# Optimization experiments

Measured on AMD Instinct MI355X. Metric: run time of the kernel, lower is better.

Reference implementation:

```python
"""One inference step of a hybrid causal decoder trunk: DEPTH interleaved layers, two request groups, one set of weights.

Layer i (mixer = i mod 3, DeepNorm post-norm, alpha = (2*DEPTH)**0.25, macaron channel mixer):
  x <- LN(alpha*x + 0.5*SwiGLU_1(x))
  x <- LN(alpha*x + Mixer_{i mod 3}(x))
  x <- LN(alpha*x + 0.5*SwiGLU_2(x))
Mixer 0 (layers 0, 3): dilated sliding-window attention, 3 head groups with (window, dilation) =
  (128,1), (512,4), (2048,16); each query reads itself and the keys at distances d, 2d, ... <= window
  (129 keys per group); partial rotary (first quarter of head dims, theta 500000); the groups' outputs
  for head slot h are merged with weights proportional to their softmax denominators.
Mixer 1 (layer 1): gated DeltaNet (short causal conv on q/k/v, L2-normed q/k, per-head decay, delta rule, gated RMSNorm).
Mixer 2 (layer 2): Mamba-2 SSD (grouped B/C, causal conv on x/B/C, SiLU gate, grouped gated RMSNorm).

Inputs:
  x_prompt (BATCH, SEQ, D_MODEL), positions 0..SEQ-1 (fresh sequences, zero initial state)
  x_sample (DEC_BATCH, DEC_SEQ, D_MODEL), positions PAST_LEN..PAST_LEN+DEC_SEQ-1
  cache_a_kv_w{128,512,2048}: (N_A_LAYERS, DEC_BATCH, min(W, PAST_LEN), 2, A_HEADS, A_HEAD_DIM)
      rotated keys [.., 0] and values [.., 1] of the last min(W, PAST_LEN) positions, oldest first
  state_b_ssm  (N_B_LAYERS, DEC_BATCH, B_V_HEADS, B_HEAD_DIM, B_HEAD_DIM)   delta-rule matrix (key x value)
  state_b_conv (N_B_LAYERS, DEC_BATCH, B_CONV-1, B_CONV_DIM)                last pre-conv q/k/v rows
  state_c_ssm  (N_C_LAYERS, DEC_BATCH, C_HEADS, C_HEAD_DIM, C_D_STATE)      SSD state
  state_c_conv (N_C_LAYERS, DEC_BATCH, C_CONV-1, C_CONV_DIM)                last pre-conv x/B/C rows
Returns the tuple
  (y_prompt (BATCH, SEQ, D_MODEL), y_sample (DEC_BATCH, DEC_SEQ, D_MODEL),
   a128_p (N_A_LAYERS, BATCH, min(128,SEQ), 2, A_HEADS, A_HEAD_DIM), a128_s (N_A_LAYERS, DEC_BATCH, min(128,PAST_LEN), 2, A_HEADS, A_HEAD_DIM),
   a512_p, a512_s, a2048_p, a2048_s  (same layout with W = 512, 2048),
   b_ssm_p (N_B_LAYERS, BATCH, ...), b_ssm_s (N_B_LAYERS, DEC_BATCH, ...),
   b_conv_p, b_conv_s, c_ssm_p, c_ssm_s, c_conv_p, c_conv_s)  each in the layout of its state input.
"""
import math
import jax
import jax.numpy as jnp
from jax import lax

D_MODEL = 2048
BATCH = 2
SEQ = 4096
DEPTH = 4
DEC_BATCH = 8
DEC_SEQ = 4
PAST_LEN = 16384

N_MIXERS = 3
N_A_LAYERS = (DEPTH + 2) // 3
N_B_LAYERS = (DEPTH + 1) // 3
N_C_LAYERS = DEPTH // 3
DN_ALPHA = (2.0 * DEPTH) ** 0.25
DN_BETA = (8.0 * DEPTH) ** -0.25
LN_EPS = 1e-5
RMS_EPS = 1e-6
D_FF = 5632
CHUNK = 64

A_WINDOWS = (128, 512, 2048)
A_DILATIONS = (1, 4, 16)
A_GROUPS = 3
A_HEADS = 8
A_HEAD_DIM = 128
A_ROT_DIM = A_HEAD_DIM // 4
A_SPAN = 128
A_BLOCK = 128
ROPE_THETA = 500000.0
A_QKV = 3 * A_GROUPS * A_HEADS * A_HEAD_DIM

B_QK_HEADS = 16
B_V_HEADS = 32
B_HEAD_DIM = 128
B_CONV = 4
B_KEY_DIM = B_QK_HEADS * B_HEAD_DIM
B_VAL_DIM = B_V_HEADS * B_HEAD_DIM
B_CONV_DIM = 2 * B_KEY_DIM + B_VAL_DIM
B_IN = B_CONV_DIM + B_VAL_DIM + 2 * B_V_HEADS

C_D_INNER = 2 * D_MODEL
C_HEAD_DIM = 64
C_HEADS = C_D_INNER // C_HEAD_DIM
C_GROUPS = 8
C_D_STATE = 128
C_CONV = 4
C_CONV_DIM = C_D_INNER + 2 * C_GROUPS * C_D_STATE
C_IN = C_D_INNER + C_CONV_DIM + C_HEADS


F32 = jnp.float32


def layer_norm(x, g, b):
    xf = x.astype(F32)
    mu = jnp.mean(xf, -1, keepdims=True)
    xc = xf - mu
    var = jnp.mean(xc * xc, -1, keepdims=True)
    return (xc * lax.rsqrt(var + LN_EPS) * g.astype(F32) + b.astype(F32)).astype(x.dtype)


def post_norm(x, f, g, b):
    return layer_norm(DN_ALPHA * x + f, g, b)


def swiglu(x, w_gu, w_down):
    gate, up = jnp.split(x @ w_gu, 2, axis=-1)
    return (jax.nn.silu(gate) * up) @ w_down


def causal_conv(u, prev, w):
    K = w.shape[0]
    T = u.shape[1]
    full = jnp.concatenate([prev.astype(u.dtype), u], axis=1)
    out = full[:, 0:T] * w[0]
    for j in range(1, K):
        out = out + full[:, j:j + T] * w[j]
    return out, full[:, T:]


def _pad_time(t, tp):
    return jnp.pad(t, [(0, 0), (0, tp - t.shape[1])] + [(0, 0)] * (t.ndim - 2))


def _chunk(t, c):
    bn, tp = t.shape[:2]
    return jnp.moveaxis(t.reshape(bn, tp // c, c, *t.shape[2:]), 1, 0)


def rope_partial(x, pos):
    half = A_ROT_DIM // 2
    inv_freq = ROPE_THETA ** (-jnp.arange(half, dtype=F32) / half)
    ang = pos.astype(F32)[:, None] * inv_freq[None, :]
    cos = jnp.cos(ang)[:, None, :]
    sin = jnp.sin(ang)[:, None, :]
    xr = x[..., :A_ROT_DIM].astype(F32)
    x1, x2 = xr[..., :half], xr[..., half:]
    rot = jnp.concatenate([x1 * cos - x2 * sin, x2 * cos + x1 * sin], -1).astype(x.dtype)
    return jnp.concatenate([rot, x[..., A_ROT_DIM:]], -1)


def a_project(x, pos, w_qkv):
    bn, t, _ = x.shape
    qkv = (x @ w_qkv).reshape(bn, t, 3, A_GROUPS * A_HEADS, A_HEAD_DIM)
    q = rope_partial(qkv[:, :, 0], pos)
    k = rope_partial(qkv[:, :, 1], pos)
    v = qkv[:, :, 2]
    split = lambda z: z.reshape(bn, t, A_GROUPS, A_HEADS, A_HEAD_DIM)
    return split(q), split(k), split(v)


def _attend(s, mask):
    s = jnp.where(mask, s, -jnp.inf)
    m = jnp.max(s, -1, keepdims=True)
    p = jnp.exp(s - m)
    l = jnp.sum(p, -1, keepdims=True)
    return p / l, (m + jnp.log(l))[..., 0]


def dilated_group_prompt(q, k, v, dil):
    bn, t, h, dh = q.shape
    period = dil * A_BLOCK
    tp = -(-t // period) * period
    L = tp // dil
    nb = L // A_BLOCK

    def by_stride(z):
        z = _pad_time(z, tp).reshape(bn, L, dil, h, dh).transpose(0, 2, 1, 3, 4)
        return z.reshape(bn, dil, nb, A_BLOCK, h, dh)

    def with_prev(z):
        prev = jnp.pad(z, ((0, 0), (0, 0), (1, 0), (0, 0), (0, 0), (0, 0)))[:, :, :-1]
        return jnp.concatenate([prev, z], axis=3)

    qb = by_stride(q)
    kk = with_prev(by_stride(k))
    vv = with_prev(by_stride(v))
    s = jnp.einsum('brnqhd,brnkhd->brnhqk', qb, kk, preferred_element_type=F32) * (A_HEAD_DIM ** -0.5)
    qi = jnp.arange(A_BLOCK)[:, None]
    ki = jnp.arange(2 * A_BLOCK)[None, :]
    dist = A_BLOCK + qi - ki
    band = (dist >= 0) & (dist <= A_SPAN)
    has_prev = (jnp.arange(nb) > 0)[:, None, None] | (ki >= A_BLOCK)[None]
    mask = (band[None] & has_prev)[:, None]
    p, lse = _attend(s, mask)
    o = jnp.einsum('brnhqk,brnkhd->brnqhd', p, vv.astype(F32))
    o = o.reshape(bn, dil, L, h, dh).transpose(0, 2, 1, 3, 4).reshape(bn, tp, h, dh)[:, :t]
    lse = lse.transpose(0, 1, 2, 4, 3).reshape(bn, dil, L, h).transpose(0, 2, 1, 3).reshape(bn, tp, h)[:, :t]
    return o, lse


def dilated_group_sample(q, k_all, v_all, dil):
    t = q.shape[1]
    wb = k_all.shape[1] - t
    idx = wb + jnp.arange(t)[:, None] - dil * jnp.arange(A_SPAN + 1)[None, :]
    valid = idx >= 0
    idx = jnp.maximum(idx, 0)
    kg = k_all[:, idx]
    vg = v_all[:, idx]
    s = jnp.einsum('bthd,btkhd->bhtk', q, kg, preferred_element_type=F32) * (A_HEAD_DIM ** -0.5)
    p, lse = _attend(s, valid[None, None])
    o = jnp.einsum('bhtk,btkhd->bthd', p, vg.astype(F32))
    return o, lse.transpose(0, 2, 1)


def a_merge(outs, lses, w_o, dtype):
    o = jnp.stack(outs)
    wts = jax.nn.softmax(jnp.stack(lses), axis=0)
    o = jnp.einsum('gbthd,gbth->bthd', o, wts)
    bn, t = o.shape[:2]
    return o.reshape(bn, t, A_HEADS * A_HEAD_DIM).astype(dtype) @ w_o


def mixer_a_prompt(x, w_qkv, w_o):
    t = x.shape[1]
    q, k, v = a_project(x, jnp.arange(t), w_qkv)
    outs, lses, rows = [], [], []
    for g in range(A_GROUPS):
        o, lse = dilated_group_prompt(q[:, :, g], k[:, :, g], v[:, :, g], A_DILATIONS[g])
        outs.append(o)
        lses.append(lse)
        keep = min(A_WINDOWS[g], t)
        rows.append(jnp.stack([k[:, t - keep:, g], v[:, t - keep:, g]], axis=2))
    return a_merge(outs, lses, w_o, x.dtype), rows


def mixer_a_sample(x, bufs, w_qkv, w_o):
    t = x.shape[1]
    q, k, v = a_project(x, PAST_LEN + jnp.arange(t), w_qkv)
    outs, lses, rows = [], [], []
    for g in range(A_GROUPS):
        buf = bufs[g]
        wb = buf.shape[1]
        k_all = jnp.concatenate([buf[:, :, 0], k[:, :, g].astype(buf.dtype)], axis=1)
        v_all = jnp.concatenate([buf[:, :, 1], v[:, :, g].astype(buf.dtype)], axis=1)
        o, lse = dilated_group_sample(q[:, :, g], k_all, v_all, A_DILATIONS[g])
        outs.append(o)
        lses.append(lse)
        rows.append(jnp.stack([k_all, v_all], axis=2)[:, t:t + wb])
    return a_merge(outs, lses, w_o, x.dtype), rows


def l2norm(z):
    zf = z.astype(F32)
    return zf * lax.rsqrt(jnp.sum(zf * zf, -1, keepdims=True) + 1e-6)


def gated_delta_chunked(q, k, v, g, beta, s0):
    bn, t, h, dk = q.shape
    c = min(CHUNK, t)
    tp = -(-t // c) * c
    q = q * dk ** -0.5
    xs = [_chunk(_pad_time(z, tp), c) for z in (q, k, v, g, beta)]
    xs[3] = jnp.cumsum(xs[3], axis=2)
    ii = jnp.arange(c)[:, None]
    jj = jnp.arange(c)[None, :]
    incl = ii >= jj
    strict = ii > jj
    eye = jnp.eye(c, dtype=F32)

    def step(S, inp):
        q_c, k_c, v_c, g_c, b_c = inp
        gh = g_c.transpose(0, 2, 1)
        decay = jnp.exp(jnp.where(incl, gh[..., :, None] - gh[..., None, :], -jnp.inf))
        kb = k_c * b_c[..., None]
        lmat = jnp.where(strict, jnp.einsum('bihd,bjhd->bhij', kb, k_c) * decay, 0.0)
        rhs = jnp.concatenate([v_c * b_c[..., None], kb * jnp.exp(g_c)[..., None]], -1).transpose(0, 2, 1, 3)
        sol = lax.linalg.triangular_solve(lmat + eye, rhs, left_side=True, lower=True, unit_diagonal=True)
        dv = v_c.shape[-1]
        u, w = sol[..., :dv], sol[..., dv:]
        v_new = u - jnp.einsum('bhcd,bhde->bhce', w, S)
        qk = jnp.where(incl, jnp.einsum('bihd,bjhd->bhij', q_c, k_c) * decay, 0.0)
        o = (jnp.einsum('bihd,bhde->bihe', q_c * jnp.exp(g_c)[..., None], S)
             + jnp.einsum('bhij,bhje->bihe', qk, v_new))
        k_dec = k_c * jnp.exp(g_c[:, -1:] - g_c)[..., None]
        S = S * jnp.exp(gh[..., -1])[..., None, None] + jnp.einsum('bchd,bhce->bhde', k_dec, v_new)
        return S, o

    S, o = lax.scan(step, s0, tuple(xs))
    o = jnp.moveaxis(o, 0, 1).reshape(bn, tp, h, -1)[:, :t]
    return o, S


def mixer_b(x, s0, conv0, w_in, conv_w, a_log, dt_bias, norm_w, w_out):
    bn, t, _ = x.shape
    qkv, z, b_raw, a_raw = jnp.split(x @ w_in, [B_CONV_DIM, B_CONV_DIM + B_VAL_DIM,
                                                B_CONV_DIM + B_VAL_DIM + B_V_HEADS], axis=-1)
    qkv, conv_new = causal_conv(qkv, conv0, conv_w)
    qkv = jax.nn.silu(qkv)
    q, k, v = jnp.split(qkv, [B_KEY_DIM, 2 * B_KEY_DIM], axis=-1)
    rep = B_V_HEADS // B_QK_HEADS
    q = jnp.repeat(l2norm(q.reshape(bn, t, B_QK_HEADS, B_HEAD_DIM)), rep, axis=2)
    k = jnp.repeat(l2norm(k.reshape(bn, t, B_QK_HEADS, B_HEAD_DIM)), rep, axis=2)
    v = v.reshape(bn, t, B_V_HEADS, B_HEAD_DIM).astype(F32)
    beta = jax.nn.sigmoid(b_raw.astype(F32))
    g = -jnp.exp(a_log.astype(F32)) * jax.nn.softplus(a_raw.astype(F32) + dt_bias.astype(F32))
    o, s_new = gated_delta_chunked(q, k, v, g, beta, s0.astype(F32))
    o = o * lax.rsqrt(jnp.mean(o * o, -1, keepdims=True) + RMS_EPS) * norm_w.astype(F32)
    o = o * jax.nn.silu(z.reshape(bn, t, B_V_HEADS, B_HEAD_DIM).astype(F32))
    y = o.reshape(bn, t, B_VAL_DIM).astype(x.dtype) @ w_out
    return y, s_new, conv_new


def ssd_chunked(x, dt, a, bm, cm, h0):
    bn, t = x.shape[:2]
    c = min(CHUNK, t)
    tp = -(-t // c) * c
    la = dt * a
    xs = [_chunk(_pad_time(z, tp), c) for z in (x, dt, la, bm, cm)]
    xs[2] = jnp.cumsum(xs[2], axis=2)
    tri = (jnp.arange(c)[:, None] >= jnp.arange(c)[None, :])[None, :, :, None, None]

    def step(h, inp):
        x_c, dt_c, acs, b_c, c_c = inp
        decay = jnp.exp(jnp.where(tri, acs[:, :, None] - acs[:, None, :], -jnp.inf))
        cb = jnp.einsum('bign,bjgn->bijg', c_c, b_c)
        y = jnp.einsum('bijg,bijgh,bjghp->bighp', cb, decay, dt_c[..., None] * x_c)
        y = y + jnp.einsum('bign,bghpn->bighp', c_c, h) * jnp.exp(acs)[..., None]
        w_end = jnp.exp(acs[:, -1:] - acs) * dt_c
        h = (h * jnp.exp(acs[:, -1])[..., None, None]
             + jnp.einsum('bjgn,bjghp->bghpn', b_c, w_end[..., None] * x_c))
        return h, y

    h, y = lax.scan(step, h0, tuple(xs))
    y = jnp.moveaxis(y, 0, 1).reshape(bn, tp, *x.shape[2:])[:, :t]
    return y, h


def mixer_c(x, h0, conv0, w_in, conv_w, conv_b, dt_bias, a_log, d_skip, norm_w, w_out):
    bn, t, _ = x.shape
    hg = C_HEADS // C_GROUPS
    z, xbc, dt = jnp.split(x @ w_in, [C_D_INNER, C_D_INNER + C_CONV_DIM], axis=-1)
    xbc, conv_new = causal_conv(xbc, conv0, conv_w)
    xbc = jax.nn.silu(xbc + conv_b)
    xs, bm, cm = jnp.split(xbc, [C_D_INNER, C_D_INNER + C_GROUPS * C_D_STATE], axis=-1)
    xs = xs.reshape(bn, t, C_GROUPS, hg, C_HEAD_DIM).astype(F32)
    bm = bm.reshape(bn, t, C_GROUPS, C_D_STATE).astype(F32)
    cm = cm.reshape(bn, t, C_GROUPS, C_D_STATE).astype(F32)
    dt = jax.nn.softplus(dt.astype(F32) + dt_bias.astype(F32)).reshape(bn, t, C_GROUPS, hg)
    a = -jnp.exp(a_log.astype(F32)).reshape(C_GROUPS, hg)
    h0 = h0.astype(F32).reshape(bn, C_GROUPS, hg, C_HEAD_DIM, C_D_STATE)
    y, h_new = ssd_chunked(xs, dt, a, bm, cm, h0)
    y = y + d_skip.astype(F32).reshape(C_GROUPS, hg)[..., None] * xs
    y = y.reshape(bn, t, C_D_INNER) * jax.nn.silu(z.astype(F32))
    yg = y.reshape(bn, t, C_GROUPS, C_D_INNER // C_GROUPS)
    yg = yg * lax.rsqrt(jnp.mean(yg * yg, -1, keepdims=True) + RMS_EPS)
    y = yg.reshape(bn, t, C_D_INNER) * norm_w.astype(F32)
    out = y.astype(x.dtype) @ w_out
    return out, h_new.reshape(bn, C_HEADS, C_HEAD_DIM, C_D_STATE), conv_new


def setup_inputs(seed: int = 0) -> dict:
    key = jax.random.key(seed)
    ks = list(jax.random.split(key, 40))

    def nrm(shape, scale):
        return scale * jax.random.normal(ks.pop(), shape, F32)

    def dt_bias(shape):
        u = jax.random.uniform(ks.pop(), shape, F32)
        dt = jnp.exp(u * (math.log(0.1) - math.log(0.001)) + math.log(0.001))
        return dt + jnp.log(-jnp.expm1(-dt))

    def a_log(shape):
        return jnp.log(jax.random.uniform(ks.pop(), shape, F32, 1.0, 16.0))

    d = D_MODEL
    inp = {}
    inp['x_prompt'] = nrm((BATCH, SEQ, d), 1.0)
    inp['x_sample'] = nrm((DEC_BATCH, DEC_SEQ, d), 1.0)
    for w in A_WINDOWS:
        inp['cache_a_kv_w%d' % w] = nrm((N_A_LAYERS, DEC_BATCH, min(w, PAST_LEN), 2, A_HEADS, A_HEAD_DIM), 1.0)
    inp['state_b_ssm'] = nrm((N_B_LAYERS, DEC_BATCH, B_V_HEADS, B_HEAD_DIM, B_HEAD_DIM), 0.1)
    inp['state_b_conv'] = nrm((N_B_LAYERS, DEC_BATCH, B_CONV - 1, B_CONV_DIM), 1.0)
    inp['state_c_ssm'] = nrm((N_C_LAYERS, DEC_BATCH, C_HEADS, C_HEAD_DIM, C_D_STATE), 0.1)
    inp['state_c_conv'] = nrm((N_C_LAYERS, DEC_BATCH, C_CONV - 1, C_CONV_DIM), 1.0)
    inp['ln_g'] = 1.0 + nrm((DEPTH, 3, d), 0.02)
    inp['ln_b'] = nrm((DEPTH, 3, d), 0.02)
    inp['ffn1_w_gu'] = nrm((DEPTH, d, 2 * D_FF), d ** -0.5)
    inp['ffn1_w_down'] = nrm((DEPTH, D_FF, d), DN_BETA * D_FF ** -0.5)
    inp['ffn2_w_gu'] = nrm((DEPTH, d, 2 * D_FF), d ** -0.5)
    inp['ffn2_w_down'] = nrm((DEPTH, D_FF, d), DN_BETA * D_FF ** -0.5)
    inp['a_w_qkv'] = nrm((N_A_LAYERS, d, A_QKV), d ** -0.5)
    inp['a_w_o'] = nrm((N_A_LAYERS, A_HEADS * A_HEAD_DIM, d), DN_BETA * (A_HEADS * A_HEAD_DIM) ** -0.5)
    inp['b_w_in'] = nrm((N_B_LAYERS, d, B_IN), d ** -0.5)
    inp['b_conv_w'] = nrm((N_B_LAYERS, B_CONV, B_CONV_DIM), B_CONV ** -0.5)
    inp['b_a_log'] = a_log((N_B_LAYERS, B_V_HEADS))
    inp['b_dt_bias'] = dt_bias((N_B_LAYERS, B_V_HEADS))
    inp['b_norm_w'] = 1.0 + nrm((N_B_LAYERS, B_HEAD_DIM), 0.02)
    inp['b_w_out'] = nrm((N_B_LAYERS, B_VAL_DIM, d), DN_BETA * B_VAL_DIM ** -0.5)
    inp['c_w_in'] = nrm((N_C_LAYERS, d, C_IN), d ** -0.5)
    inp['c_conv_w'] = nrm((N_C_LAYERS, C_CONV, C_CONV_DIM), C_CONV ** -0.5)
    inp['c_conv_b'] = nrm((N_C_LAYERS, C_CONV_DIM), 0.02)
    inp['c_dt_bias'] = dt_bias((N_C_LAYERS, C_HEADS))
    inp['c_a_log'] = a_log((N_C_LAYERS, C_HEADS))
    inp['c_d'] = 1.0 + nrm((N_C_LAYERS, C_HEADS), 0.1)
    inp['c_norm_w'] = 1.0 + nrm((N_C_LAYERS, C_D_INNER), 0.02)
    inp['c_w_out'] = nrm((N_C_LAYERS, C_D_INNER, d), DN_BETA * C_D_INNER ** -0.5)
    return inp


def reference(x_prompt, x_sample, cache_a_kv_w128, cache_a_kv_w512, cache_a_kv_w2048,
              state_b_ssm, state_b_conv, state_c_ssm, state_c_conv,
              ln_g, ln_b, ffn1_w_gu, ffn1_w_down, ffn2_w_gu, ffn2_w_down,
              a_w_qkv, a_w_o,
              b_w_in, b_conv_w, b_a_log, b_dt_bias, b_norm_w, b_w_out,
              c_w_in, c_conv_w, c_conv_b, c_dt_bias, c_a_log, c_d, c_norm_w, c_w_out):
    a_bufs = (cache_a_kv_w128, cache_a_kv_w512, cache_a_kv_w2048)
    out_dtype = x_prompt.dtype
    xp, xs = x_prompt, x_sample
    bp = xp.shape[0]
    a_p = [[] for _ in range(A_GROUPS)]
    a_s = [[] for _ in range(A_GROUPS)]
    b_ssm_p, b_ssm_s, b_conv_p, b_conv_s = [], [], [], []
    c_ssm_p, c_ssm_s, c_conv_p, c_conv_s = [], [], [], []
    for i in range(DEPTH):
        kind, j = i % N_MIXERS, i // N_MIXERS
        xp = post_norm(xp, 0.5 * swiglu(xp, ffn1_w_gu[i], ffn1_w_down[i]), ln_g[i, 0], ln_b[i, 0])
        xs = post_norm(xs, 0.5 * swiglu(xs, ffn1_w_gu[i], ffn1_w_down[i]), ln_g[i, 0], ln_b[i, 0])
        if kind == 0:
            mp, rows_p = mixer_a_prompt(xp, a_w_qkv[j], a_w_o[j])
            ms, rows_s = mixer_a_sample(xs, [buf[j] for buf in a_bufs], a_w_qkv[j], a_w_o[j])
            for g in range(A_GROUPS):
                a_p[g].append(rows_p[g])
                a_s[g].append(rows_s[g])
        elif kind == 1:
            s0 = jnp.zeros((bp, B_V_HEADS, B_HEAD_DIM, B_HEAD_DIM), F32)
            cv0 = jnp.zeros((bp, B_CONV - 1, B_CONV_DIM), xp.dtype)
            mp, sp, cp = mixer_b(xp, s0, cv0, b_w_in[j], b_conv_w[j], b_a_log[j], b_dt_bias[j], b_norm_w[j], b_w_out[j])
            ms, ss, cs = mixer_b(xs, state_b_ssm[j], state_b_conv[j], b_w_in[j], b_conv_w[j], b_a_log[j],
                                 b_dt_bias[j], b_norm_w[j], b_w_out[j])
            b_ssm_p.append(sp)
            b_ssm_s.append(ss)
            b_conv_p.append(cp)
            b_conv_s.append(cs)
        else:
            h0 = jnp.zeros((bp, C_HEADS, C_HEAD_DIM, C_D_STATE), F32)
            cv0 = jnp.zeros((bp, C_CONV - 1, C_CONV_DIM), xp.dtype)
            mp, hp, cp = mixer_c(xp, h0, cv0, c_w_in[j], c_conv_w[j], c_conv_b[j], c_dt_bias[j], c_a_log[j],
                                 c_d[j], c_norm_w[j], c_w_out[j])
            ms, hs, cs = mixer_c(xs, state_c_ssm[j], state_c_conv[j], c_w_in[j], c_conv_w[j], c_conv_b[j],
                                 c_dt_bias[j], c_a_log[j], c_d[j], c_norm_w[j], c_w_out[j])
            c_ssm_p.append(hp)
            c_ssm_s.append(hs)
            c_conv_p.append(cp)
            c_conv_s.append(cs)
        xp = post_norm(xp, mp, ln_g[i, 1], ln_b[i, 1])
        xs = post_norm(xs, ms, ln_g[i, 1], ln_b[i, 1])
        xp = post_norm(xp, 0.5 * swiglu(xp, ffn2_w_gu[i], ffn2_w_down[i]), ln_g[i, 2], ln_b[i, 2])
        xs = post_norm(xs, 0.5 * swiglu(xs, ffn2_w_gu[i], ffn2_w_down[i]), ln_g[i, 2], ln_b[i, 2])

    st = lambda lst: jnp.stack(lst).astype(out_dtype)
    return (xp, xs,
            st(a_p[0]), st(a_s[0]), st(a_p[1]), st(a_s[1]), st(a_p[2]), st(a_s[2]),
            st(b_ssm_p), st(b_ssm_s), st(b_conv_p), st(b_conv_s),
            st(c_ssm_p), st(c_ssm_s), st(c_conv_p), st(c_conv_s))
```

## Files before the change

### kernel.hip

```cpp
#include <hip/hip_runtime.h>
#include <cstdio>
#include <cstdint>
#ifndef MK_MULTI
#define MK_MULTI 0
#endif
namespace pg8 {
#define PG8_LAS __attribute__((address_space(3)))
typedef unsigned short bf16_t;
typedef short bf16x8 __attribute__((ext_vector_type(8)));
typedef float f32x4 __attribute__((ext_vector_type(4)));
typedef unsigned u32x4 __attribute__((ext_vector_type(4)));
constexpr int BM = 256, BK = 64, HALF = 128, HTB = HALF * BK * 2  , STAGE_BYTES = 8 * HTB, NXCD = 8, WGM = 8;

__host__ __device__ __forceinline__ int lds_byte(int r, int c) { const int st = (r >> 4) * 2 + (c >> 5), rr = r & 15, cc = c & 31, ob = rr * 64 + cc * 2; return st * 1024 + (ob ^ (((ob >> 9) & 1) << 5)); }
__host__ __device__ __forceinline__ void stage_rc(int b, int& R, int& C) { const int st = b / 1024, sb = b % 1024, swz = sb ^ (((sb >> 9) & 1) << 5); R = (st >> 1) * 16 + swz / 64; C = (st & 1) * 32 + (swz % 64) / 2; }
__host__ __device__ __forceinline__ int perm32(int rho) { const int n = rho >> 4, i = rho & 15; return 8 * (i >> 2) + 4 * n + (i & 3); }

struct Unit { int pm, pn; };
struct Gemm { const bf16_t* A; const bf16_t* Bt; int M, N, K; };

struct StaticOrder {
    int nM, nN, nwg, G, c;
    __host__ __device__ void init(int M, int N, int G_, int c_) { nM = M / BM; nN = N / BM; nwg = nM * nN; G = G_; c = c_; }
    __host__ __device__ bool next(int i, Unit& u) const {
        const long L = (long)i * G + c; if (L >= nwg) return false;
        int wgid = (int)L; { const int q = nwg / NXCD, r = nwg % NXCD, xcd = wgid % NXCD, off = wgid / NXCD; wgid = (xcd < r ? xcd * (q + 1) : r * (q + 1) + (xcd - r) * q) + off; }
        const int nig = WGM * nN, gid = wgid / nig, fm = gid * WGM, gsz = (nM - fm) < WGM ? (nM - fm) : WGM;
        u.pm = fm + ((wgid % nig) % gsz); u.pn = (wgid % nig) / gsz; return true;
    }
    __device__ __forceinline__ void a_ready(const Unit&) const {}
    __device__ __forceinline__ void done(const Unit&) const {}
};


template <class Epi, class Sched, bool ALIGN_EPI = false, bool SP2 = false>
__device__ __forceinline__ void gemm_phase(PG8_LAS unsigned char* lds, const Gemm g, const Sched& S, const Epi& E, const int tid) {
    const int wid = __builtin_amdgcn_readfirstlane(tid >> 6), lane = tid & 63, wr = wid >> 2, wc = wid & 3, fr = lane & 15, fq = lane >> 4;
    const int K = g.K, nt = K / BK;
    unsigned voffA[2], voffB[2];
#pragma unroll
    for (int i = 0; i < 2; ++i) { int R, C; stage_rc(tid * 16 + i * 8192, R, C); const int Rb = Epi::PERM ? ((R & ~31) + perm32(R & 31)) : R;
        voffA[i] = (unsigned)(R * K + C) * 2u; voffB[i] = (unsigned)(Rb * K + C) * 2u; }
    const size_t kstep = (size_t)(BK * 2);
    const size_t hstep = (size_t)HALF * K * 2;
    const size_t tstep = 2 * hstep;
    const unsigned ldsw = (unsigned)wid * 1024u;
    const int aoff = lds_byte(wr * 64 + fr, fq * 8), boff = lds_byte(wc * 32 + fr, fq * 8);
#define PG8_SA(b, h) (((b) * 2 + (h)) * HTB)
#define PG8_SB(b, h) ((4 + (b) * 2 + (h)) * HTB)
#define PG8_STAGE(bufoff, gbase, voff) do { _Pragma("unroll") for (int _i = 0; _i < 2; ++_i) \
        __builtin_amdgcn_global_load_lds((const unsigned*)((const char*)(gbase) + (voff)[_i]), (PG8_LAS unsigned*)(lds + (bufoff) + ldsw + _i * 8192), 16, 0, 0); } while (0)
#define PG8_LDA(dst, b, h) do { _Pragma("unroll") for (int m = 0; m < 4; ++m) _Pragma("unroll") for (int k = 0; k < 2; ++k) dst[m][k] = *(const PG8_LAS bf16x8*)(lds + PG8_SA(b, h) + aoff + m * 2048 + k * 1024); } while (0)
#define PG8_LDB(dst, b, h) do { _Pragma("unroll") for (int n = 0; n < 2; ++n) _Pragma("unroll") for (int k = 0; k < 2; ++k) dst[n][k] = *(const PG8_LAS bf16x8*)(lds + PG8_SB(b, h) + boff + n * 2048 + k * 1024); } while (0)
#define PG8_MMA(ai, bj, At, Bt) do { __builtin_amdgcn_s_setprio(1); _Pragma("unroll") for (int m = 0; m < 4; ++m) _Pragma("unroll") for (int n = 0; n < 2; ++n) _Pragma("unroll") for (int k = 0; k < 2; ++k) \
        acc[ai][bj][m][n] = __builtin_amdgcn_mfma_f32_16x16x32_bf16(Bt[n][k], At[m][k], acc[ai][bj][m][n], 0, 0, 0); __builtin_amdgcn_s_setprio(0); } while (0)
#define PG8_WAIT_V(n) asm volatile("s_waitcnt vmcnt(" #n ")" ::: "memory")
#define PG8_WAIT_L(n) asm volatile("s_waitcnt lgkmcnt(" #n ")" ::: "memory")
#define PG8_BAR __builtin_amdgcn_s_barrier()
#define PG8_SCHED __builtin_amdgcn_sched_barrier(0)
    Unit cur, nxt; int ui = 0;
    if (!S.next(0, cur)) return;
    f32x4 acc[2][2][4][2];
#pragma unroll
    for (int a = 0; a < 2; ++a)
#pragma unroll
        for (int b = 0; b < 2; ++b)
#pragma unroll
            for (int m = 0; m < 4; ++m)
#pragma unroll
                for (int n = 0; n < 2; ++n) acc[a][b][m][n] = (f32x4){0.f, 0.f, 0.f, 0.f};
    bf16x8 At[4][2], B0[2][2], B1[2][2];
    const char* cA = (const char*)g.A + (size_t)cur.pm * tstep; const char* cB = (const char*)g.Bt + (size_t)cur.pn * tstep;
    S.a_ready(cur);
    if constexpr (SP2) {
        PG8_STAGE(PG8_SB(0, 0), cB, voffB); PG8_STAGE(PG8_SB(0, 1), cB + hstep, voffB); PG8_STAGE(PG8_SA(0, 0), cA, voffA); PG8_STAGE(PG8_SA(0, 1), cA + hstep, voffA);
        if (wr == 1) PG8_BAR;
        PG8_WAIT_V(2); PG8_BAR;
        PG8_STAGE(PG8_SB(1, 0), cB + kstep, voffB); PG8_STAGE(PG8_SA(1, 0), cA + kstep, voffA); PG8_STAGE(PG8_SB(1, 1), cB + hstep + kstep, voffB);
        PG8_WAIT_V(6); PG8_BAR;
    } else {
        PG8_STAGE(PG8_SB(0, 0), cB, voffB); PG8_STAGE(PG8_SA(0, 0), cA, voffA); PG8_STAGE(PG8_SB(0, 1), cB + hstep, voffB); PG8_STAGE(PG8_SA(0, 1), cA + hstep, voffA);
        if (wr == 1) PG8_BAR;
        PG8_WAIT_V(4); PG8_BAR;
        PG8_STAGE(PG8_SB(1, 0), cB + kstep, voffB); PG8_STAGE(PG8_SA(1, 0), cA + kstep, voffA); PG8_STAGE(PG8_SB(1, 1), cB + hstep + kstep, voffB);
        PG8_WAIT_V(6); PG8_BAR;
    }
    for (;;) {
        const bool has_next = S.next(ui + 1, nxt);
        const char* nA = has_next ? (const char*)g.A + (size_t)nxt.pm * tstep : cA; const char* nB = has_next ? (const char*)g.Bt + (size_t)nxt.pn * tstep : cB;
        for (int t = 0; t < nt; t += 2) {
            const bool last = (t == nt - 2);
            const char* a1 = cA + (size_t)(t + 1) * kstep;
            const char* a2 = last ? nA : cA + (size_t)(t + 2) * kstep; const char* b2 = last ? nB : cB + (size_t)(t + 2) * kstep;
            const char* a3 = a2 + kstep; const char* b3 = b2 + kstep;
            if (last && has_next) S.a_ready(nxt);
            if constexpr (SP2) {
            PG8_LDB(B0, 0, 0); PG8_LDB(B1, 0, 1); PG8_SCHED; PG8_LDA(At, 0, 0); PG8_STAGE(PG8_SA(1, 1), a1 + hstep, voffA);
            PG8_WAIT_V(8); PG8_WAIT_L(0); PG8_BAR; PG8_MMA(0, 0, At, B0); PG8_MMA(0, 1, At, B1); PG8_BAR; PG8_SCHED;
            PG8_LDA(At, 0, 1); PG8_STAGE(PG8_SB(0, 0), b2, voffB); PG8_STAGE(PG8_SB(0, 1), b2 + hstep, voffB); PG8_STAGE(PG8_SA(0, 0), a2, voffA);
            PG8_WAIT_V(8); PG8_WAIT_L(0); PG8_BAR; PG8_MMA(1, 0, At, B0); PG8_MMA(1, 1, At, B1); PG8_BAR; PG8_SCHED;
            PG8_LDB(B0, 1, 0); PG8_LDB(B1, 1, 1); PG8_SCHED; PG8_LDA(At, 1, 0); PG8_STAGE(PG8_SA(0, 1), a2 + hstep, voffA);
            PG8_WAIT_V(8); PG8_WAIT_L(0); PG8_BAR; PG8_MMA(0, 0, At, B0); PG8_MMA(0, 1, At, B1); PG8_BAR; PG8_SCHED;
            PG8_LDA(At, 1, 1); PG8_STAGE(PG8_SB(1, 0), b3, voffB); PG8_STAGE(PG8_SB(1, 1), b3 + hstep, voffB); PG8_STAGE(PG8_SA(1, 0), a3, voffA);
            PG8_WAIT_V(8); PG8_WAIT_L(0); PG8_BAR; PG8_MMA(1, 0, At, B0); PG8_MMA(1, 1, At, B1); PG8_BAR; PG8_SCHED;
            } else {
            PG8_LDB(B0, 0, 0); PG8_SCHED; PG8_LDA(At, 0, 0); PG8_STAGE(PG8_SA(1, 1), a1 + hstep, voffA);
            PG8_WAIT_L(8); PG8_BAR; PG8_WAIT_L(0); PG8_MMA(0, 0, At, B0); PG8_BAR; PG8_SCHED;
            PG8_LDB(B1, 0, 1); PG8_STAGE(PG8_SB(0, 0), b2, voffB);
            PG8_BAR; PG8_WAIT_L(0); PG8_MMA(0, 1, At, B1); PG8_BAR;
            PG8_LDA(At, 0, 1); PG8_STAGE(PG8_SA(0, 0), a2, voffA);
            PG8_BAR; PG8_WAIT_L(0); PG8_MMA(1, 0, At, B0); PG8_BAR; PG8_SCHED;
            PG8_STAGE(PG8_SB(0, 1), b2 + hstep, voffB);
            PG8_WAIT_V(6); PG8_BAR; PG8_MMA(1, 1, At, B1); PG8_BAR;
            PG8_LDB(B0, 1, 0); PG8_SCHED; PG8_LDA(At, 1, 0); PG8_STAGE(PG8_SA(0, 1), a2 + hstep, voffA);
            PG8_WAIT_L(8); PG8_BAR; PG8_WAIT_L(0); PG8_MMA(0, 0, At, B0); PG8_BAR; PG8_SCHED;
            PG8_LDB(B1, 1, 1); PG8_STAGE(PG8_SB(1, 0), b3, voffB);
            PG8_BAR; PG8_WAIT_L(0); PG8_MMA(0, 1, At, B1); PG8_BAR;
            PG8_LDA(At, 1, 1); PG8_STAGE(PG8_SA(1, 0), a3, voffA);
            PG8_BAR; PG8_WAIT_L(0); PG8_MMA(1, 0, At, B0); PG8_BAR; PG8_SCHED;
            PG8_STAGE(PG8_SB(1, 1), b3 + hstep, voffB);
            PG8_WAIT_V(6); PG8_BAR; PG8_MMA(1, 1, At, B1); PG8_BAR;
            }
        }
        if constexpr (ALIGN_EPI) { if (wr == 0) PG8_BAR; }
        if constexpr (!Epi::AFTER_DRAIN) { E(acc, cur, wr, wc, fr, fq); S.done(cur); }
        if (!has_next) break;
#pragma unroll
        for (int a = 0; a < 2; ++a)
#pragma unroll
            for (int b = 0; b < 2; ++b)
#pragma unroll
                for (int m = 0; m < 4; ++m)
#pragma unroll
                    for (int n = 0; n < 2; ++n) acc[a][b][m][n] = (f32x4){0.f, 0.f, 0.f, 0.f};
        cur = nxt; cA = nA; cB = nB; ++ui;
        if constexpr (ALIGN_EPI) { if (wr == 1) PG8_BAR; }
    }
    PG8_WAIT_V(0);
    if constexpr (!ALIGN_EPI) { if (wr == 0) PG8_BAR; }
    PG8_BAR;
    if constexpr (Epi::AFTER_DRAIN) { E.fused(acc, cur, wr, wc, fr, fq, lds, wid, lane); S.done(cur); }
#undef PG8_SA
#undef PG8_SB
#undef PG8_STAGE
#undef PG8_LDA
#undef PG8_LDB
#undef PG8_MMA
#undef PG8_WAIT_V
#undef PG8_WAIT_L
#undef PG8_BAR
#undef PG8_SCHED
}
}
#define GAS __attribute__((address_space(1)))
#define LAS __attribute__((address_space(3)))
typedef unsigned short bf16;
typedef unsigned char uchar;
typedef float f32x4 __attribute__((ext_vector_type(4)));
typedef float f32x2 __attribute__((ext_vector_type(2)));
typedef float f32x16 __attribute__((ext_vector_type(16)));
typedef short bf16x8 __attribute__((ext_vector_type(8)));
typedef short s16x4 __attribute__((ext_vector_type(4)));
typedef unsigned u32x4 __attribute__((ext_vector_type(4)));
typedef unsigned u32x2 __attribute__((ext_vector_type(2)));
typedef __bf16 hbf16x2 __attribute__((ext_vector_type(2)));
#define DI __device__ __forceinline__

DI unsigned pk2(float a, float b) { f32x2 v = {a, b}; hbf16x2 r = __builtin_convertvector(v, hbf16x2); return __builtin_bit_cast(unsigned, r); }
DI float bf2f(unsigned short b) { return __uint_as_float(((unsigned)b) << 16); }
DI float bflo(unsigned u) { return __uint_as_float(u << 16); }
DI float bfhi(unsigned u) { return __uint_as_float(u & 0xffff0000u); }
DI u32x2 pk4(f32x4 v) { u32x2 r; r.x = pk2(v[0], v[1]); r.y = pk2(v[2], v[3]); return r; }
DI float wave_sum(float v) {
#pragma unroll
    for (int o = 1; o < 64; o <<= 1) v += __shfl_xor(v, o);
    return v;
}
DI float wave_max(float v) {
#pragma unroll
    for (int o = 1; o < 64; o <<= 1) v = fmaxf(v, __shfl_xor(v, o));
    return v;
}
DI float silu_f(float x) { return x / (1.f + __expf(-x)); }
DI float sigmoid_f(float x) { return 1.f / (1.f + __expf(-x)); }
DI float softplus_f(float x) { return x > 20.f ? x : log1pf(__expf(x)); }
DI int crow(int r, int h) { return (r & 3) + 8 * (r >> 2) + 4 * h; }
template <class T> DI T ldg(const void* base, unsigned off) { return *(const T*)((const char*)base + off); }
template <class T> DI void stg(void* base, unsigned off, T v) { *(T*)((char*)base + off) = v; }

constexpr int DM = 2048, TP = 4096, NBP = 2, MP = NBP * TP, MS = 32, MALL = MP + MS, DFF = 5632, NGU = 2 * DFF;
constexpr int AQKV = 9216, BIN = 12352, BINM = 12288, CIN = 10304, CINM = 10240;
constexpr float DN_ALPHA = 1.6817928305074290f;
constexpr float LN_EPS = 1e-5f, RMS_EPS = 1e-6f;
constexpr int PASTLEN = 16384;

constexpr size_t O_YP = 0, O_YS = O_YP + (size_t)MP * DM, O_A128P = O_YS + (size_t)MS * DM,
    O_A128S = O_A128P + 1048576, O_A512P = O_A128S + 4194304, O_A512S = O_A512P + 4194304, O_A2048P = O_A512S + 16777216,
    O_A2048S = O_A2048P + 16777216, O_BSSMP = O_A2048S + 67108864, O_BSSMS = O_BSSMP + 1048576, O_BCONVP = O_BSSMS + 4194304,
    O_BCONVS = O_BCONVP + 49152, O_CSSMP = O_BCONVS + 196608, O_CSSMS = O_CSSMP + 1048576, O_CCONVP = O_CSSMS + 4194304,
    O_CCONVS = O_CCONVP + 36864, O_END = O_CCONVS + 147456;

constexpr size_t MiB = 1u << 20;
constexpr size_t WS_CTL = 0, CTL_ZERO_BYTES = 1 * MiB;
constexpr size_t WS_ROPE = 1 * MiB;
constexpr size_t WS_ZS = 2 * MiB, ZS_ONE = (size_t)MS * DM * 4;
constexpr size_t WS_W = 8 * MiB;
constexpr size_t GU_BYTES = (size_t)NGU * DM * 2, DN_BYTES = (size_t)DM * DFF * 2, FFN_BYTES = GU_BYTES + DN_BYTES;
constexpr size_t WS_WA = WS_W + 8 * FFN_BYTES, AQ_BYTES = (size_t)AQKV * DM * 2, AO_BYTES = (size_t)DM * 1024 * 2, A_BYTES = AQ_BYTES + AO_BYTES;
constexpr size_t WS_WB = WS_WA + 2 * A_BYTES, BI_BYTES = (size_t)BIN * DM * 2, BO_BYTES = (size_t)DM * 4096 * 2;
constexpr size_t WS_WC = WS_WB + BI_BYTES + BO_BYTES, CI_BYTES = (size_t)CIN * DM * 2, CO_BYTES = BO_BYTES;
constexpr size_t WS_XB = WS_WC + CI_BYTES + CO_BYTES;
constexpr size_t WS_ZP = WS_XB + (size_t)MALL * DM * 2;
constexpr size_t WS_H = WS_ZP + (size_t)MP * DM * 4;
constexpr size_t WS_MIX = WS_H + (size_t)MALL * DFF * 2;
constexpr size_t MA_QKV = WS_MIX, MA_QKVS = MA_QKV + (size_t)MP * AQKV * 2, MA_OG = MA_QKVS + (size_t)MS * AQKV * 4,
    MA_LSE = MA_OG + (size_t)3 * MP * 1024 * 2, MA_O = MA_LSE + (size_t)3 * MP * 8 * 4, MA_END = MA_O + (size_t)MALL * 1024 * 2;
constexpr size_t MB_PB = WS_MIX, MB_EB = MB_PB + (size_t)MP * BINM * 2, MB_PBS = MB_EB + (size_t)MP * 64 * 4, MB_WG = MB_PBS + (size_t)MS * BIN * 4,
    MB_UG = MB_WG + (size_t)MP * 32 * 128 * 2, MB_QG = MB_UG + (size_t)MP * 32 * 128 * 2, MB_KG = MB_QG + (size_t)MP * 16 * 128 * 2,
    MB_QKG = MB_KG + (size_t)MP * 16 * 128 * 2, MB_GCG = MB_QKG + (size_t)2 * 32 * 64 * 64 * 64 * 2, MB_YB = MB_GCG + (size_t)MP * 32 * 4,
    MB_END = MB_YB + (size_t)MALL * 4096 * 2;
constexpr size_t MC_PC = WS_MIX, MC_EC = MC_PC + (size_t)MP * CINM * 2, MC_PCS = MC_EC + (size_t)MP * 64 * 4, MC_SS = MC_PCS + (size_t)MS * CIN * 4,
    MC_YC = MC_SS + (size_t)MP * 64 * 4, MC_END = MC_YC + (size_t)MALL * 4096 * 2;
constexpr size_t WS_END = (MB_END > MA_END ? (MB_END > MC_END ? MB_END : MC_END) : (MA_END > MC_END ? MA_END : MC_END));
static_assert(MA_QKVS % 256 == 0 && MA_OG % 256 == 0 && MA_O % 256 == 0 && MB_EB % 256 == 0 && MB_WG % 256 == 0 && MB_YB % 256 == 0 && MC_YC % 256 == 0 && WS_MIX % 256 == 0, "alignment");

constexpr int CW_BAR = 4096;
constexpr int SCR_BYTES = 143360, MISC_OFF = SCR_BYTES, LDS_BYTES = 147456;
constexpr int NWAVES = 8;

struct WDesc { const float* src; bf16* dst; int K, N, mode, item0; };
constexpr int NWD = 24;
struct Args { const float* in[31]; float* out; unsigned char* ws; WDesc wd[NWD]; int nitems; int pad; };

struct Frame {
    LAS uchar* lds;
    int tid, lane, wave, G, gw, NGW, bid;
};
#define XB_TMO      128
#define XB_XCNT(j)  (256  + 64 * (j))
#define XB_XSUB(j)  (1280 + 64 * (j))
#define XB_XGEN(j)  (2304 + 64 * (j))
#define XB_TOP      3328
#define XB_TOPGEN   3392
#define XCD_BAR_WORDS 3456
#define XB_SPIN_CAP (1u << 18)

__device__ __forceinline__ unsigned xb_ld(unsigned* p)              { return __hip_atomic_load(p, __ATOMIC_RELAXED, __HIP_MEMORY_SCOPE_AGENT); }
__device__ __forceinline__ unsigned xb_add(unsigned* p, unsigned v) { return __hip_atomic_fetch_add(p, v, __ATOMIC_RELAXED, __HIP_MEMORY_SCOPE_AGENT); }
__device__ __forceinline__ unsigned xb_xcc_id() { return (unsigned)__builtin_amdgcn_s_getreg((3 << 11) | 20) & 0xFu; }
#define XB_SPIN(cond, bar) do { unsigned _sp = 0; while (cond) { __builtin_amdgcn_s_sleep(1); \
    if ((++_sp & 255u) == 0u) { if (xb_ld(&(bar)[XB_TMO])) break; if (_sp > XB_SPIN_CAP) { atomicAdd(&(bar)[XB_TMO], 1u); break; } } } } while (0)

struct XcdBarrier {
    unsigned* bar; unsigned x;
    volatile LAS unsigned* st;
};

__device__ __forceinline__ XcdBarrier xcd_barrier_post(unsigned* bar, volatile LAS unsigned* st) {
    XcdBarrier b; b.bar = bar; b.x = xb_xcc_id(); b.st = st;
    if (threadIdx.x == 0) (void)xb_add(&bar[XB_XCNT(b.x)], 1u);
    return b;
}
__device__ __forceinline__ void xcd_barrier_complete(unsigned* bar, unsigned x, unsigned& nloc, unsigned& nx) {
    const unsigned G = gridDim.x * gridDim.y * gridDim.z;
    unsigned sum, cnt, mine, sp = 0u;
    for (;;) {
        sum = 0u; cnt = 0u; mine = 0u;
#pragma unroll
        for (unsigned j = 0; j < 16; ++j) { const unsigned c = xb_ld(&bar[XB_XCNT(j)]); sum += c; cnt += (c > 0u) ? 1u : 0u; mine = (j == x) ? c : mine; }
        if (sum == G) break;
        __builtin_amdgcn_s_sleep(1);
        if ((++sp & 255u) == 0u) { if (xb_ld(&bar[XB_TMO])) break; if (sp > XB_SPIN_CAP) { atomicAdd(&bar[XB_TMO], 1u); break; } }
    }
    nloc = mine > 0u ? mine : 1u; nx = cnt > 0u ? cnt : 1u;
}

__device__ __forceinline__ void xcd_barrier(const XcdBarrier& b) {
    asm volatile("s_waitcnt vmcnt(0)" ::: "memory");
    __syncthreads();
    if (threadIdx.x == 0) {
        unsigned* bar = b.bar;
        __builtin_amdgcn_s_waitcnt(0);
        unsigned nloc = b.st[0], nx = b.st[1];
        if (nloc == 0u) { xcd_barrier_complete(bar, b.x, nloc, nx); b.st[0] = nloc; b.st[1] = nx; }
        const unsigned old = xb_add(&bar[XB_XSUB(b.x)], 1u);
        const unsigned gen = old / nloc;
        if (old + 1u == (gen + 1u) * nloc) {
            __builtin_amdgcn_fence(__ATOMIC_RELEASE, "agent");
            asm volatile("s_waitcnt vmcnt(0)" ::: "memory");
            const unsigned og = xb_add(&bar[XB_TOP], 1u);
            const unsigned tg = og / nx;
            if (og + 1u == (tg + 1u) * nx) xb_add(&bar[XB_TOPGEN], 1u);
            else XB_SPIN(xb_ld(&bar[XB_TOPGEN]) == tg, bar);
            __builtin_amdgcn_fence(__ATOMIC_ACQUIRE, "agent");
            xb_add(&bar[XB_XGEN(b.x)], 1u);
            asm volatile("s_waitcnt vmcnt(0)" ::: "memory");
        } else {
            XB_SPIN(xb_ld(&bar[XB_XGEN(b.x)]) == gen, bar);
            __builtin_amdgcn_fence(__ATOMIC_ACQUIRE, "agent");
            asm volatile("s_waitcnt vmcnt(0)" ::: "memory");
        }
    }
    __syncthreads();
}
struct FSwiglu {
    bf16* H;
    DI void operator()(int row, int col, f32x4 lo, f32x4 hi) const {
        f32x4 r;
#pragma unroll
        for (int e = 0; e < 4; ++e) r[e] = silu_f(lo[e]) * hi[e];
        *(u32x2*)(H + (size_t)row * DFF + ((col >> 5) << 4) + (col & 15)) = pk4(r);
    }
};
struct FResid {
    const float* X; float* Z; long zrow_off; float s; int atomic, add_x;
    DI void operator()(int row, int col, f32x4 lo, f32x4 hi) const {
        const float* xp = X + (size_t)row * DM + col;
        float* zp = Z + ((long)row - zrow_off) * DM + col;
        f32x4 a = lo * s, b = hi * s;
        if (add_x) { a += *(const f32x4*)xp * DN_ALPHA; b += *(const f32x4*)(xp + 16) * DN_ALPHA; }
        if (atomic) {
#pragma unroll
            for (int e = 0; e < 4; ++e) { atomicAdd(zp + e, a[e]); atomicAdd(zp + 16 + e, b[e]); }
        } else { *(f32x4*)zp = a; *(f32x4*)(zp + 16) = b; }
    }
};
struct FBf16 {
    bf16* P; int ld;
    DI void operator()(int row, int col, f32x4 lo, f32x4 hi) const {
        bf16* p = P + (size_t)row * ld + col;
        *(u32x2*)p = pk4(lo); *(u32x2*)(p + 16) = pk4(hi);
    }
};
struct FF32 {
    float* P; int ld, row_off, col_off;
    DI void operator()(int row, int col, f32x4 lo, f32x4 hi) const {
        float* p = P + (size_t)(row - row_off) * ld + (col - col_off);
        *(f32x4*)p = lo; *(f32x4*)(p + 16) = hi;
    }
};
struct FQkv {
    bf16* QKV; float* QKVS; const float* rope; float* out; int j;
    DI void operator()(int row, int col, f32x4 lo, f32x4 hi) const {
        const int s = col / 3072, rem = col - s * 3072, g = rem >> 10, hh = (rem >> 7) & 7, d = rem & 127;
        const bool smp = row >= MP;
        const int pidx = smp ? TP + ((row - MP) & 3) : (row & (TP - 1));
        if (s < 2 && d < 16) {
            const f32x4 c = *(const f32x4*)(rope + (size_t)pidx * 32 + d), sn = *(const f32x4*)(rope + (size_t)pidx * 32 + 16 + d);
            const f32x4 x1 = lo, x2 = hi;
            lo = x1 * c - x2 * sn; hi = x2 * c + x1 * sn;
        }
        const int keep = 128 << (2 * g);
        if (!smp) {
            bf16* p = QKV + (size_t)row * AQKV + col;
            *(u32x2*)p = pk4(lo); *(u32x2*)(p + 16) = pk4(hi);
            if (s >= 1) {
                const int t = row & (TP - 1), b = row >> 12;
                if (t >= TP - keep) {
                    float* dst = out + (g == 0 ? O_A128P : g == 1 ? O_A512P : O_A2048P) + ((((size_t)(j * NBP + b) * keep + (t - (TP - keep))) * 2 + (s - 1)) * 8 + hh) * 128 + d;
                    *(f32x4*)dst = lo; *(f32x4*)(dst + 16) = hi;
                }
            }
        } else {
            const int r = row - MP, b = r >> 2, t = r & 3;
            float* p = QKVS + (size_t)r * AQKV + col;
            *(f32x4*)p = lo; *(f32x4*)(p + 16) = hi;
            if (s >= 1) {
                float* dst = out + (g == 0 ? O_A128S : g == 1 ? O_A512S : O_A2048S) + ((((size_t)(j * 8 + b) * keep + (keep - 4 + t)) * 2 + (s - 1)) * 8 + hh) * 128 + d;
                *(f32x4*)dst = lo; *(f32x4*)(dst + 16) = hi;
            }
        }
    }
};
template <class F> struct EpiWrap {
    static constexpr bool PERM = false, AFTER_DRAIN = false;
    F f;
    DI void operator()(const pg8::f32x4 (&acc)[2][2][4][2], const pg8::Unit& u, int wr, int wc, int fr, int fq) const {
#pragma unroll
        for (int ai = 0; ai < 2; ++ai)
#pragma unroll
            for (int m = 0; m < 4; ++m) {
                const int row = u.pm * 256 + ai * 128 + wr * 64 + m * 16 + fr;
#pragma unroll
                for (int bj = 0; bj < 2; ++bj) f(row, u.pn * 256 + bj * 128 + wc * 32 + 4 * fq, acc[ai][bj][m][0], acc[ai][bj][m][1]);
            }
    }
};

template <int NF, class F>
DI void skinny_unit(const Frame& Fr, const bf16* A, int lda, int row0, const bf16* Wt, int K, int f0, int kbeg, int klen, const F& f) {
    const int lane = Fr.lane, w = Fr.wave, r = lane & 31, h = lane >> 5;
    const int kw = klen >> 3, k0 = kbeg + w * kw;
    f32x16 acc[NF];
#pragma unroll
    for (int nf = 0; nf < NF; ++nf)
#pragma unroll
        for (int i = 0; i < 16; ++i) acc[nf][i] = 0.f;
    const bf16* ap = A + (size_t)(row0 + r) * lda + k0 + 8 * h;
    const bf16* wp = Wt + (size_t)(f0 + r) * K + k0 + 8 * h;
#pragma unroll 4
    for (int k = 0; k < kw; k += 16) {
        const bf16x8 b = *(const bf16x8*)(ap + k);
#pragma unroll
        for (int nf = 0; nf < NF; ++nf) {
            const bf16x8 a = *(const bf16x8*)(wp + (size_t)nf * 32 * K + k);
            acc[nf] = __builtin_amdgcn_mfma_f32_32x32x16_bf16(a, b, acc[nf], 0, 0, 0);
        }
    }
    LAS float* red = (LAS float*)Fr.lds;
#pragma unroll
    for (int nf = 0; nf < NF; ++nf)
#pragma unroll
        for (int i = 0; i < 16; ++i) red[((w * NF + nf) * 16 + i) * 64 + lane] = acc[nf][i];
    __syncthreads();
    if (w < 2 * NF) {
        const int nf = w >> 1, g = w & 1;
        f32x4 lo = {0.f, 0.f, 0.f, 0.f}, hi = {0.f, 0.f, 0.f, 0.f};
#pragma unroll
        for (int ww = 0; ww < 8; ++ww)
#pragma unroll
            for (int e = 0; e < 4; ++e) {
                lo[e] += red[((ww * NF + nf) * 16 + 4 * g + e) * 64 + lane];
                hi[e] += red[((ww * NF + nf) * 16 + 4 * g + 8 + e) * 64 + lane];
            }
        f(row0 + r, f0 + 32 * nf + 8 * g + 4 * h, lo, hi);
    }
    __syncthreads();
}
#define MFMA32(a, b, c) __builtin_amdgcn_mfma_f32_32x32x16_bf16((a), (b), (c), 0, 0, 0)
DI s16x4 lds_tr(LAS const uchar* p) { return __builtin_amdgcn_ds_read_tr16_b64_v4i16((LAS s16x4*)p); }
DI bf16x8 frag_xk(LAS const uchar* base, int ld, int x0, int k0, int lane) {
    return *(LAS const bf16x8*)(base + (x0 + (lane & 31)) * ld + (k0 + 8 * (lane >> 5)) * 2);
}
DI bf16x8 frag_kx(LAS const uchar* base, int ld, int x0, int k0, int lane) {
    const int h = lane >> 5, blk = (lane >> 4) & 1, q = (lane & 15) >> 2, p = lane & 3;
    LAS const uchar* a = base + (k0 + 8 * h + q) * ld + (x0 + 16 * blk + 4 * p) * 2;
    const s16x4 lo = lds_tr(a), hi = lds_tr(a + 4 * ld);
    return __builtin_shufflevector(lo, hi, 0, 1, 2, 3, 4, 5, 6, 7);
}
DI bf16x8 frag_kx_perm(LAS const uchar* base, int ld, int x0, int k0, int lane) {
    const int h = lane >> 5, blk = (lane >> 4) & 1, q = (lane & 15) >> 2, p = lane & 3;
    LAS const uchar* a = base + (k0 + 4 * h + q) * ld + (x0 + 16 * blk + 4 * p) * 2;
    const s16x4 lo = lds_tr(a), hi = lds_tr(a + 8 * ld);
    return __builtin_shufflevector(lo, hi, 0, 1, 2, 3, 4, 5, 6, 7);
}
DI bf16x8 pack_step(const f32x16& x, int s) {
    u32x4 p;
    p.x = pk2(x[8 * s + 0], x[8 * s + 1]); p.y = pk2(x[8 * s + 2], x[8 * s + 3]); p.z = pk2(x[8 * s + 4], x[8 * s + 5]); p.w = pk2(x[8 * s + 6], x[8 * s + 7]);
    return __builtin_bit_cast(bf16x8, p);
}
DI f32x16 zero16() { f32x16 z;
#pragma unroll
    for (int i = 0; i < 16; ++i) z[i] = 0.f; return z; }
template <bool A_KX, bool B_KX>
DI f32x16 mm_tile(f32x16 acc, LAS const uchar* A, int lda, int am0, LAS const uchar* B, int ldb, int bn0, int ksteps, int lane) {
#pragma unroll 1
    for (int s = 0; s < ksteps; ++s) {
        const bf16x8 a = A_KX ? frag_kx(A, lda, am0, 16 * s, lane) : frag_xk(A, lda, am0, 16 * s, lane);
        const bf16x8 b = B_KX ? frag_kx(B, ldb, bn0, 16 * s, lane) : frag_xk(B, ldb, bn0, 16 * s, lane);
        acc = MFMA32(a, b, acc);
    }
    return acc;
}

DI void tr_item(const WDesc& d, int item, LAS float* scr, int lane) {
    const int nnt = d.N >> 6, kt = item / nnt, nt = item - kt * nnt, k0 = kt << 6, n0 = nt << 6;
    const float* src = d.src + (size_t)k0 * d.N + n0 + 4 * (lane & 15);
#pragma unroll 8
    for (int i = 0; i < 16; ++i) {
        const int kk = 4 * i + (lane >> 4);
        const f32x4 v = *(const f32x4*)(src + (size_t)kk * d.N);
        LAS float* s = scr + kk * 65 + 4 * (lane & 15);
        s[0] = v[0]; s[1] = v[1]; s[2] = v[2]; s[3] = v[3];
    }
    asm volatile("s_waitcnt lgkmcnt(0)" ::: "memory");
    const int c = lane & 7;
#pragma unroll
    for (int j = 0; j < 8; ++j) {
        const int n = (lane >> 3) + 8 * j;
        LAS const float* s = scr + (8 * c) * 65 + n;
        u32x4 o; o.x = pk2(s[0], s[65]); o.y = pk2(s[2 * 65], s[3 * 65]); o.z = pk2(s[4 * 65], s[5 * 65]); o.w = pk2(s[6 * 65], s[7 * 65]);
        const int ns = n0 + n;
        int drow = ns;
        if (d.mode == 1) { const int jj = ns < DFF ? ns : ns - DFF; drow = ((jj >> 4) << 5) + (ns < DFF ? 0 : 16) + (jj & 15); }
        *(u32x4*)(d.dst + (size_t)drow * d.K + k0 + 8 * c) = o;
    }
    asm volatile("s_waitcnt lgkmcnt(0)" ::: "memory");
}
DI void prologue(const Frame& F, const Args& a) {
    uchar* ws = a.ws;
    LAS float* scr = (LAS float*)(F.lds + F.wave * 16640);
    for (int it = F.gw; it < a.nitems; it += F.NGW) {
        int m = 0;
#pragma unroll 1
        for (int q = 1; q < NWD; ++q) if (it >= a.wd[q].item0) m = q;
        tr_item(a.wd[m], it - a.wd[m].item0, scr, F.lane);
    }
    const int gt = F.gw * 64 + F.lane, NT = F.NGW * 64;
    {
        float* rope = (float*)(ws + WS_ROPE);
        for (int i = gt; i < 4100 * 16; i += NT) {
            const int pidx = i >> 4, f = i & 15;
            const int pos = pidx < TP ? pidx : PASTLEN + (pidx - TP);
            const float inv = exp2f(-(float)f * (18.931568569324174f / 16.f));
            const float ang = (float)pos * inv;
            const double rev = (double)ang * 0.15915494309189535;
            const float fr = (float)(rev - floor(rev));
            rope[(size_t)pidx * 32 + f] = __builtin_amdgcn_cosf(fr);
            rope[(size_t)pidx * 32 + 16 + f] = __builtin_amdgcn_sinf(fr);
        }
    }
    { f32x4* z = (f32x4*)(ws + WS_ZS); const f32x4 zz = {0.f, 0.f, 0.f, 0.f}; for (int i = gt; i < (int)(12 * ZS_ONE / 16); i += NT) z[i] = zz; }
    {
        float* X = a.out; bf16* XB = (bf16*)(ws + WS_XB);
        for (int i = gt; i < MALL * DM / 4; i += NT) {
            const size_t e = (size_t)i * 4;
            const f32x4 v = e < (size_t)MP * DM ? *(const f32x4*)(a.in[0] + e) : *(const f32x4*)(a.in[1] + (e - (size_t)MP * DM));
            *(f32x4*)(X + e) = v; *(u32x2*)(XB + e) = pk4(v);
        }
    }
    {
        const size_t outs_off[3] = {O_A128S, O_A512S, O_A2048S};
#pragma unroll
        for (int g = 0; g < 3; ++g) {
            const int wb = 128 << (2 * g);
            const int per = (wb - 4) * 2048 / 4, tot = 16 * per;
            const float* src = a.in[2 + g]; float* dst = a.out + outs_off[g];
            for (int i = gt; i < tot; i += NT) {
                const int blk = i / per, o = i - blk * per;
                const size_t base = (size_t)blk * wb * 2048;
                *(f32x4*)(dst + base + (size_t)o * 4) = *(const f32x4*)(src + base + 8192 + (size_t)o * 4);
            }
        }
    }
}

DI void ln_phase(const Frame& F, const float* Zp, const float* Zs, const float* g, const float* b, float* X, bf16* XB) {
    f32x4 gv[8], bv[8];
#pragma unroll
    for (int j = 0; j < 8; ++j) { gv[j] = *(const f32x4*)(g + 4 * F.lane + 256 * j); bv[j] = *(const f32x4*)(b + 4 * F.lane + 256 * j); }
    for (int row = F.gw; row < MALL; row += F.NGW) {
        const float* z = row < MP ? Zp + (size_t)row * DM : Zs + (size_t)(row - MP) * DM;
        f32x4 v[8]; float s = 0.f;
#pragma unroll
        for (int j = 0; j < 8; ++j) { v[j] = *(const f32x4*)(z + 4 * F.lane + 256 * j); s += (v[j][0] + v[j][1]) + (v[j][2] + v[j][3]); }
        const float mean = wave_sum(s) * (1.f / DM); float s2 = 0.f;
#pragma unroll
        for (int j = 0; j < 8; ++j) { v[j] = v[j] - mean; s2 += (v[j][0] * v[j][0] + v[j][1] * v[j][1]) + (v[j][2] * v[j][2] + v[j][3] * v[j][3]); }
        const float rstd = 1.f / sqrtf(wave_sum(s2) * (1.f / DM) + LN_EPS);
        float* xo = X + (size_t)row * DM + 4 * F.lane; bf16* xb = XB + (size_t)row * DM + 4 * F.lane;
#pragma unroll
        for (int j = 0; j < 8; ++j) { const f32x4 y = v[j] * rstd * gv[j] + bv[j]; *(f32x4*)(xo + 256 * j) = y; *(u32x2*)(xb + 256 * j) = pk4(y); }
    }
}
DI void attn_prompt_unit(const Frame& F, int u, const bf16* QKV, bf16* OG, float* LSE, bf16* O) {
    const int b = u >> 6, hd = (u >> 3) & 7, ck = u & 7;
    const int lane = F.lane, w = F.wave, qi = lane & 31, h = lane >> 5;
    constexpr int LDV = 272;
    LAS uchar* Vl = F.lds + w * (32 * LDV);
    const float SC = 0.08838834764831845f * 1.4426950408889634f;
    for (int it = 0; it < 6; ++it) {
        const int tl = w + 8 * it, g = tl >> 4, idx = tl & 15;
        const int dil = 1 << (2 * g);
        int r, Lb;
        if (g == 0) { r = 0; Lb = ck * 512 + 32 * idx; } else if (g == 1) { r = idx & 3; Lb = ck * 128 + 32 * (idx >> 2); } else { r = idx; Lb = ck * 32; }
        const int rowb = b * TP;
        const int colQ = g * 1024 + hd * 128, colK = 3072 + colQ, colV = 6144 + colQ;
        bf16x8 qf[8];
        {
            const unsigned qo = (unsigned)(((rowb + r + dil * (Lb + qi)) * AQKV + colQ + 8 * h) * 2);
#pragma unroll
            for (int s = 0; s < 8; ++s) qf[s] = ldg<bf16x8>(QKV, qo + 32 * s);
        }
        f32x16 st[5];
#pragma unroll
        for (int kb = 0; kb < 5; ++kb) {
            int Lk = Lb - 128 + 32 * kb + qi; if (Lk < 0) Lk = 0;
            const unsigned ko = (unsigned)(((rowb + r + dil * Lk) * AQKV + colK + 8 * h) * 2);
            f32x16 acc = zero16();
#pragma unroll
            for (int s = 0; s < 8; ++s) { const bf16x8 kf = ldg<bf16x8>(QKV, ko + 32 * s); acc = MFMA32(kf, qf[s], acc); }
            st[kb] = acc;
        }
        float m = -INFINITY;
        {
            int lo = qi; if (128 - Lb > lo) lo = 128 - Lb;
            const int a0 = 4 * h - lo, b0 = 128 + qi - 4 * h;
#pragma unroll
            for (int kb = 0; kb < 5; ++kb)
#pragma unroll
                for (int i = 0; i < 16; ++i) {
                    const int cst = 32 * kb + (i & 3) + 8 * (i >> 2);
                    const unsigned msk = (unsigned)(((a0 + cst) | (b0 - cst)) >> 31);
                    const unsigned xb = __float_as_uint(st[kb][i] * SC);
                    const float sv = __uint_as_float((xb & ~msk) | (0xff800000u & msk));
                    st[kb][i] = sv; m = fmaxf(m, sv);
                }
        }
        m = fmaxf(m, __shfl_xor(m, 32));
        float l = 0.f;
#pragma unroll
        for (int kb = 0; kb < 5; ++kb)
#pragma unroll
            for (int i = 0; i < 16; ++i) { const float p = exp2f(st[kb][i] - m); st[kb][i] = p; l += p; }
        l += __shfl_xor(l, 32);
        f32x16 ot[4];
#pragma unroll
        for (int c = 0; c < 4; ++c) ot[c] = zero16();
#pragma unroll
        for (int kb = 0; kb < 5; ++kb) {
#pragma unroll
            for (int i = 0; i < 8; ++i) {
                const int cid = lane + 64 * i, key = cid >> 4, ch = cid & 15;
                int Lk = Lb - 128 + 32 * kb + key; if (Lk < 0) Lk = 0;
                const u32x4 v = ldg<u32x4>(QKV, (unsigned)(((rowb + r + dil * Lk) * AQKV + colV + 8 * ch) * 2));
                *(LAS u32x4*)(Vl + key * LDV + ch * 16) = v;
            }
#pragma unroll
            for (int s = 0; s < 2; ++s) {
                const bf16x8 pb = pack_step(st[kb], s);
#pragma unroll
                for (int c = 0; c < 4; ++c) { const bf16x8 af = frag_kx_perm(Vl, LDV, 32 * c, 16 * s, lane); ot[c] = MFMA32(af, pb, ot[c]); }
            }
        }
        const float rl = 1.f / l;
        const int orow = rowb + r + dil * (Lb + qi);
        const unsigned oo = (unsigned)((((g * MP + orow) * 1024) + hd * 128 + 4 * h) * 2);
#pragma unroll
        for (int c = 0; c < 4; ++c)
#pragma unroll
            for (int gq = 0; gq < 4; ++gq) {
                f32x4 v = {ot[c][4 * gq] * rl, ot[c][4 * gq + 1] * rl, ot[c][4 * gq + 2] * rl, ot[c][4 * gq + 3] * rl};
                stg<u32x2>(OG, oo + (32 * c + 8 * gq) * 2, pk4(v));
            }
        if (h == 0) stg<float>(LSE, (unsigned)(((g * MP + orow) * 8 + hd) * 4), (m + log2f(l)) * 0.6931471805599453f);
    }
    asm volatile("s_waitcnt vmcnt(0)" ::: "memory");
    __syncthreads();
    __builtin_amdgcn_fence(__ATOMIC_ACQUIRE, "agent");
    const int l16 = F.tid & 15;
#pragma unroll 2
    for (int it = 0; it < 16; ++it) {
        const int tok = ck * 512 + (F.tid >> 4) + 32 * it;
        const int row = b * TP + tok;
        const float l0 = ldg<float>(LSE, (unsigned)((row * 8 + hd) * 4)), l1 = ldg<float>(LSE, (unsigned)(((MP + row) * 8 + hd) * 4)), l2 = ldg<float>(LSE, (unsigned)(((2 * MP + row) * 8 + hd) * 4));
        const float mx = fmaxf(l0, fmaxf(l1, l2));
        float w0 = __expf(l0 - mx), w1 = __expf(l1 - mx), w2 = __expf(l2 - mx);
        const float ws = 1.f / (w0 + w1 + w2); w0 *= ws; w1 *= ws; w2 *= ws;
        const unsigned off = (unsigned)((row * 1024 + hd * 128 + 8 * l16) * 2);
        const u32x4 a0 = ldg<u32x4>(OG, off), a1 = ldg<u32x4>(OG, off + MP * 1024 * 2), a2 = ldg<u32x4>(OG, off + 2 * MP * 1024 * 2);
        u32x4 o;
#pragma unroll
        for (int e = 0; e < 4; ++e)
            o[e] = pk2(w0 * bflo(a0[e]) + w1 * bflo(a1[e]) + w2 * bflo(a2[e]), w0 * bfhi(a0[e]) + w1 * bfhi(a1[e]) + w2 * bfhi(a2[e]));
        stg<u32x4>(O, off, o);
    }
    __syncthreads();
}

DI void attn_sample_unit(const Frame& F, int su, const float* QKVS, const float* cache0, const float* cache1, const float* cache2, int j, bf16* O) {
    const int b = su >> 5, hd = (su >> 2) & 7, t = su & 3;
    const int lane = F.lane, w = F.wave, l32 = lane & 31, hw = lane >> 5;
    LAS float* sc = (LAS float*)F.lds;
    LAS float* part = (LAS float*)(F.lds + 4096);
    if (w < 6) {
        const int g = w >> 1, half = w & 1, dil = 1 << (2 * g), wb = 128 << (2 * g);
        const int j0 = half * 65, cnt = half ? 64 : 65;
        const float* cg = (g == 0 ? cache0 : g == 1 ? cache1 : cache2) + ((size_t)(j * 8 + b) * wb) * 2048 + hd * 128 + 4 * l32;
        const float* qn = QKVS + (size_t)(b * 4) * AQKV + g * 1024 + hd * 128 + 4 * l32;
        const f32x4 q4 = *(const f32x4*)(qn + (size_t)t * AQKV);
#pragma unroll 4
        for (int it = 0; it < 33; ++it) {
            const int jl = 2 * it + hw;
            float s = 0.f;
            if (jl < cnt) {
                const int idx = wb + t - dil * (j0 + jl);
                const float* kp = idx >= wb ? qn + (size_t)(idx - wb) * AQKV + 3072 : cg + (size_t)idx * 2048;
                const f32x4 k4 = *(const f32x4*)kp;
                s = q4[0] * k4[0] + q4[1] * k4[1] + q4[2] * k4[2] + q4[3] * k4[3];
            }
#pragma unroll
            for (int o = 1; o < 32; o <<= 1) s += __shfl_xor(s, o);
            if (l32 == 0 && jl < cnt) sc[w * 80 + jl] = s * 0.08838834764831845f;
        }
        asm volatile("s_waitcnt lgkmcnt(0)" ::: "memory");
        float m = lane < cnt ? sc[w * 80 + lane] : -INFINITY;
        if (lane == 0 && cnt == 65) m = fmaxf(m, sc[w * 80 + 64]);
        m = wave_max(m);
        float lsum = 0.f; f32x4 acc = {0.f, 0.f, 0.f, 0.f};
#pragma unroll 4
        for (int it = 0; it < 33; ++it) {
            const int jl = 2 * it + hw;
            if (jl < cnt) {
                const int idx = wb + t - dil * (j0 + jl);
                const float* vp = idx >= wb ? qn + (size_t)(idx - wb) * AQKV + 6144 : cg + (size_t)idx * 2048 + 1024;
                const f32x4 v4 = *(const f32x4*)vp;
                const float p = __expf(sc[w * 80 + jl] - m);
                lsum += p; acc += v4 * p;
            }
        }
        lsum += __shfl_xor(lsum, 32);
#pragma unroll
        for (int e = 0; e < 4; ++e) acc[e] += __shfl_xor(acc[e], 32);
        if (lane == 0) { part[w * 136] = m; part[w * 136 + 1] = lsum; }
        if (lane < 32) *(LAS f32x4*)(part + w * 136 + 8 + 4 * l32) = acc;
    }
    __syncthreads();
    if (w == 0 && lane < 32) {
        float M = -INFINITY;
#pragma unroll
        for (int ww = 0; ww < 6; ++ww) M = fmaxf(M, part[ww * 136]);
        float L = 0.f; f32x4 o = {0.f, 0.f, 0.f, 0.f};
#pragma unroll
        for (int ww = 0; ww < 6; ++ww) { const float e = __expf(part[ww * 136] - M); L += part[ww * 136 + 1] * e; o += *(LAS const f32x4*)(part + ww * 136 + 8 + 4 * l32) * e; }
        o = o * (1.f / L);
        *(u32x2*)(O + (size_t)(MP + b * 4 + t) * 1024 + hd * 128 + 4 * l32) = pk4(o);
    }
    __syncthreads();
}
struct BPtrs {
    const bf16* PB; const float* EB; const float* PBS; bf16 *WG, *UG, *QG, *KG, *QKG; float* GCG; bf16* YB;
    const float *conv_w, *a_log, *dt_bias, *norm_w, *ssm0, *conv0;
    float *ssm_p, *ssm_s, *conv_p, *conv_s;
};
DI void bprep_unit(const Frame& F, int pu, const BPtrs& P) {
    const int b = pu >> 10, n = (pu >> 4) & 63, hq = pu & 15;
    int lane = F.lane, tid = F.tid; asm volatile("" : "+v"(lane), "+v"(tid));
    const int w = F.wave, t0 = n * 64;
    constexpr int LD = 272, LDT = 144;
    LAS uchar* Kl = F.lds; LAS uchar* V0l = F.lds + 17408; LAS uchar* V1l = F.lds + 34816; LAS uchar* Ql = F.lds + 52224;
    LAS float* Gkk = (LAS float*)(F.lds + 69632); LAS float* Gqk = (LAS float*)(F.lds + 86016);
    LAS float* LT = (LAS float*)(F.lds + 102400);
    LAS uchar* Tb = F.lds + 52224;
    LAS float* betaL = (LAS float*)(F.lds + 135168); LAS float* gcL = betaL + 128; LAS float* egL = gcL + 128;
    for (int it = 0; it < 8; ++it) {
        const int task = w + 8 * it, mt = task >> 4, rg = task & 15;
        const int i = 4 * rg + (lane >> 4), ch = lane & 15, t = t0 + i;
        const int cb = mt == 0 ? hq * 128 : mt == 1 ? 2048 + hq * 128 : 4096 + (2 * hq + (mt - 2)) * 128;
        const int col = cb + 8 * ch;
        float y[8];
#pragma unroll
        for (int e = 0; e < 8; ++e) y[e] = 0.f;
#pragma unroll
        for (int jj = 0; jj < 4; ++jj) {
            const int tt = t - 3 + jj;
            u32x4 x = {0u, 0u, 0u, 0u};
            if (tt >= 0) x = ldg<u32x4>(P.PB, (unsigned)(((b * TP + tt) * BINM + col) * 2));
            const f32x4 w0 = ldg<f32x4>(P.conv_w, (unsigned)((jj * 8192 + col) * 4)), w1 = ldg<f32x4>(P.conv_w, (unsigned)((jj * 8192 + col + 4) * 4));
            y[0] += bflo(x[0]) * w0[0]; y[1] += bfhi(x[0]) * w0[1]; y[2] += bflo(x[1]) * w0[2]; y[3] += bfhi(x[1]) * w0[3];
            y[4] += bflo(x[2]) * w1[0]; y[5] += bfhi(x[2]) * w1[1]; y[6] += bflo(x[3]) * w1[2]; y[7] += bfhi(x[3]) * w1[3];
        }
        float ss = 0.f;
#pragma unroll
        for (int e = 0; e < 8; ++e) { y[e] = silu_f(y[e]); ss += y[e] * y[e]; }
        if (mt < 2) {
#pragma unroll
            for (int o = 1; o < 16; o <<= 1) ss += __shfl_xor(ss, o);
            const float rn = rsqrtf(ss + 1e-6f) * (mt == 0 ? 0.08838834764831845f : 1.f);
#pragma unroll
            for (int e = 0; e < 8; ++e) y[e] *= rn;
        }
        u32x4 o; o.x = pk2(y[0], y[1]); o.y = pk2(y[2], y[3]); o.z = pk2(y[4], y[5]); o.w = pk2(y[6], y[7]);
        LAS uchar* dst = mt == 0 ? Ql : mt == 1 ? Kl : mt == 2 ? V0l : V1l;
        *(LAS u32x4*)(dst + i * LD + ch * 16) = o;
        if (mt == 0) stg<u32x4>(P.QG, (unsigned)((((b * 16 + hq) * TP + t) * 128 + 8 * ch) * 2), o);
        if (mt == 1) stg<u32x4>(P.KG, (unsigned)((((b * 16 + hq) * TP + t) * 128 + 8 * ch) * 2), o);
    }
    __syncthreads();
    {
        const int which = w >> 2, ti = (w >> 1) & 1, tj = w & 1;
        f32x16 acc = mm_tile<false, false>(zero16(), which ? Ql : Kl, LD, 32 * ti, Kl, LD, 32 * tj, 8, lane);
        LAS float* G = which ? Gqk : Gkk;
#pragma unroll
        for (int i = 0; i < 16; ++i) G[(32 * ti + crow(i, lane >> 5)) * 64 + 32 * tj + (lane & 31)] = acc[i];
    }
    if (w < 2) {
        const int hv = 2 * hq + w, t = t0 + lane;
        const float braw = ldg<float>(P.EB, (unsigned)(((b * TP + t) * 64 + hv) * 4)), araw = ldg<float>(P.EB, (unsigned)(((b * TP + t) * 64 + 32 + hv) * 4));
        const float beta = sigmoid_f(braw);
        float gc = -__expf(P.a_log[hv]) * softplus_f(araw + P.dt_bias[hv]);
#pragma unroll
        for (int o = 1; o < 64; o <<= 1) { const float v = __shfl_up(gc, o); if (lane >= o) gc += v; }
        betaL[w * 64 + lane] = beta; gcL[w * 64 + lane] = gc; egL[w * 64 + lane] = __expf(gc);
        stg<float>(P.GCG, (unsigned)(((b * 32 + hv) * TP + t) * 4), gc);
    }
    __syncthreads();
#pragma unroll 1
    for (int hvl = 0; hvl < 2; ++hvl) {
        const int hv = 2 * hq + hvl;
        for (int idx = tid; idx < 4096; idx += 512) {
            const int r = idx >> 6, c = idx & 63;
            const float gj = gcL[hvl * 64 + c], gr = gcL[hvl * 64 + r];
            LT[(hvl * 64 + r) * 64 + c] = (c > r) ? betaL[hvl * 64 + c] * Gkk[c * 64 + r] * __expf(gj - gr) : 0.f;
            const float qv = (r >= c) ? Gqk[r * 64 + c] * __expf(gr - gj) : 0.f;
            stg<bf16>(P.QKG, (unsigned)((((((b * 32 + hv) * 64 + n) * 64 + r) * 64) + c) * 2), (bf16)(pk2(qv, 0.f) & 0xffffu));
        }
    }
    __syncthreads();
    asm volatile("" : "+v"(lane), "+v"(tid));
    if (w < 2) {
        float t[64];
#pragma unroll
        for (int c = 0; c < 64; ++c) t[c] = 0.f;
        unsigned lt_a = (unsigned)(size_t)(LT + w * 4096), be_a = (unsigned)(size_t)(betaL + w * 64), eg_a = (unsigned)(size_t)(egL + w * 64);
        asm volatile("" : "+v"(lt_a), "+v"(be_a), "+v"(eg_a));
        LAS const float* lt = (LAS const float*)(size_t)lt_a; LAS const float* bel = (LAS const float*)(size_t)be_a; LAS const float* egl = (LAS const float*)(size_t)eg_a;
#pragma unroll
        for (int c = 63; c >= 0; --c) {
            asm volatile("" ::: "memory");
            float acc = (lane == c) ? 1.f : 0.f;
#pragma unroll
            for (int jb = (c + 1) >> 2; jb < 16; ++jb) {
                const f32x4 l4 = *(LAS const f32x4*)(lt + c * 64 + 4 * jb);
                acc -= t[4 * jb] * l4[0]; acc -= t[4 * jb + 1] * l4[1]; acc -= t[4 * jb + 2] * l4[2]; acc -= t[4 * jb + 3] * l4[3];
            }
            asm volatile("" : "+v"(acc) :: "memory");
            t[c] = acc;
        }
        LAS uchar* tb0 = Tb + (w * 2 + 0) * (64 * LDT) + lane * LDT; LAS uchar* tb1 = Tb + (w * 2 + 1) * (64 * LDT) + lane * LDT;
#pragma unroll
        for (int q = 0; q < 8; ++q) {
            float a[8], c2[8];
            const f32x4 b0 = *(LAS const f32x4*)(bel + 8 * q), b1 = *(LAS const f32x4*)(bel + 8 * q + 4), e0 = *(LAS const f32x4*)(egl + 8 * q), e1 = *(LAS const f32x4*)(egl + 8 * q + 4);
#pragma unroll
            for (int e = 0; e < 4; ++e) { a[e] = t[8 * q + e] * b0[e]; c2[e] = a[e] * e0[e]; a[4 + e] = t[8 * q + 4 + e] * b1[e]; c2[4 + e] = a[4 + e] * e1[e]; }
            u32x4 o0, o1; o0.x = pk2(a[0], a[1]); o0.y = pk2(a[2], a[3]); o0.z = pk2(a[4], a[5]); o0.w = pk2(a[6], a[7]);
            o1.x = pk2(c2[0], c2[1]); o1.y = pk2(c2[2], c2[3]); o1.z = pk2(c2[4], c2[5]); o1.w = pk2(c2[6], c2[7]);
            *(LAS u32x4*)(tb0 + 16 * q) = o0; *(LAS u32x4*)(tb1 + 16 * q) = o1;
        }
    }
    __syncthreads();
    asm volatile("" : "+v"(lane), "+v"(tid));
    {
        const int hvl = w >> 2, hv = 2 * hq + hvl;
#pragma unroll 1
        for (int tt = 0; tt < 4; ++tt) {
            const int id = (w & 3) * 4 + tt, which = id >> 3, ti = (id >> 2) & 1, c = id & 3;
            f32x16 acc = mm_tile<false, true>(zero16(), Tb + (hvl * 2 + which) * (64 * LDT), LDT, 32 * ti, which ? Kl : (hvl ? V1l : V0l), LD, 32 * c, 4, lane);
            bf16* dstb = which ? P.WG : P.UG;
            const unsigned dof = (unsigned)(((((b * 32 + hv) * TP + t0 + 32 * ti + 4 * (lane >> 5)) * 128) + 32 * c + (lane & 31)) * 2);
#pragma unroll
            for (int i = 0; i < 16; ++i) stg<bf16>(dstb, dof + ((i & 3) + 8 * (i >> 2)) * 256, (bf16)(pk2(acc[i], 0.f) & 0xffffu));
        }
    }
    __syncthreads();
}
DI void bchain_unit(const Frame& F, int cu, const BPtrs& P) {
    const int b = cu >> 5, hv = cu & 31, hq = hv >> 1;
    const int lane = F.lane, w = F.wave, tid = F.tid, h = lane >> 5, l32 = lane & 31;
    constexpr int LD = 272, LDQ = 144, LDO = 528;
    LAS uchar* Wl = F.lds; LAS uchar* Ql = F.lds + 17408; LAS uchar* Kl = F.lds + 34816; LAS uchar* QKl = F.lds + 52224;
    LAS uchar* Sb = F.lds + 61440; LAS uchar* VNl = F.lds + 96256; LAS uchar* VNd = F.lds + 113664;
    LAS float* gcL = (LAS float*)(F.lds + 131072); LAS float* egL = gcL + 64;
    LAS uchar* Ol = F.lds;
    const bf16* wg = P.WG + ((size_t)b * 32 + hv) * TP * 128; const bf16* ug = P.UG + ((size_t)b * 32 + hv) * TP * 128;
    const bf16* qg = P.QG + ((size_t)b * 16 + hq) * TP * 128; const bf16* kg = P.KG + ((size_t)b * 16 + hq) * TP * 128;
    const bf16* qkg = P.QKG + ((size_t)b * 32 + hv) * 64 * 4096; const float* gcg = P.GCG + ((size_t)b * 32 + hv) * TP;
    const int kb = w & 3, c0 = 2 * (w >> 2);
    f32x16 S0 = zero16(), S1 = zero16();
    for (int i = tid; i < 128 * LD / 4; i += 512) ((LAS unsigned*)Sb)[i] = 0u;
    const int ti = w >> 2, tc = w & 3;
#pragma unroll 1
    for (int n = 0; n < 64; ++n) {
        const int t0 = n * 64;
        {
            const char* wgn = (const char*)(wg + (size_t)t0 * 128); const char* qgn = (const char*)(qg + (size_t)t0 * 128); const char* kgn = (const char*)(kg + (size_t)t0 * 128);
#pragma unroll
            for (int k = 0; k < 2; ++k) {
                const int cid = tid + 512 * k, r = cid >> 4, ch = cid & 15; const unsigned go = (unsigned)(cid * 16);
                *(LAS u32x4*)(Wl + r * LD + ch * 16) = *(const u32x4*)(wgn + go);
                *(LAS u32x4*)(Ql + r * LD + ch * 16) = *(const u32x4*)(qgn + go);
                *(LAS u32x4*)(Kl + r * LD + ch * 16) = *(const u32x4*)(kgn + go);
            }
            { const int r = tid >> 3, ch = tid & 7; *(LAS u32x4*)(QKl + r * LDQ + ch * 16) = *(const u32x4*)((const char*)(qkg + (size_t)n * 4096) + (unsigned)(tid * 16)); }
        }
        if (tid < 64) { const float g = gcg[t0 + tid]; gcL[tid] = g; egL[tid] = __expf(g); }
        __syncthreads();
        const float glast = gcL[63];
        f32x16 vn = mm_tile<false, true>(zero16(), Wl, LD, 32 * ti, Sb, LD, 32 * tc, 8, lane);
        {
            const char* upb = (const char*)(ug + (size_t)(t0 + 32 * ti) * 128 + 32 * tc);
            const unsigned uo = (unsigned)((4 * h * 128 + l32) * 2);
#pragma unroll
            for (int i = 0; i < 16; ++i) {
                const int r = crow(i, h);
                const float v = bf2f(*(const bf16*)(upb + uo + (unsigned)(((i & 3) + 8 * (i >> 2)) * 256))) - vn[i];
                const float vd = v * __expf(glast - gcL[32 * ti + r]);
                *(LAS bf16*)(VNl + (32 * ti + r) * LD + (32 * tc + l32) * 2) = (bf16)(pk2(v, 0.f) & 0xffffu);
                *(LAS bf16*)(VNd + (32 * ti + r) * LD + (32 * tc + l32) * 2) = (bf16)(pk2(vd, 0.f) & 0xffffu);
            }
        }
        __syncthreads();
        f32x16 o = mm_tile<false, true>(zero16(), Ql, LD, 32 * ti, Sb, LD, 32 * tc, 8, lane);
#pragma unroll
        for (int i = 0; i < 16; ++i) o[i] *= egL[32 * ti + crow(i, h)];
        o = mm_tile<false, true>(o, QKl, LDQ, 32 * ti, VNl, LD, 32 * tc, 4, lane);
        {
            const float el = __expf(glast);
#pragma unroll
            for (int i = 0; i < 16; ++i) { S0[i] *= el; S1[i] *= el; }
            S0 = mm_tile<true, true>(S0, Kl, LD, 32 * kb, VNd, LD, 32 * c0, 4, lane);
            S1 = mm_tile<true, true>(S1, Kl, LD, 32 * kb, VNd, LD, 32 * (c0 + 1), 4, lane);
        }
        __syncthreads();
#pragma unroll
        for (int i = 0; i < 16; ++i) {
            const int r = 32 * kb + crow(i, h);
            *(LAS bf16*)(Sb + r * LD + (32 * c0 + l32) * 2) = (bf16)(pk2(S0[i], 0.f) & 0xffffu);
            *(LAS bf16*)(Sb + r * LD + (32 * (c0 + 1) + l32) * 2) = (bf16)(pk2(S1[i], 0.f) & 0xffffu);
            *(LAS float*)(Ol + (32 * ti + crow(i, h)) * LDO + (32 * tc + l32) * 4) = o[i];
        }
        __syncthreads();
        {
            const int r = tid >> 3, part = tid & 7;
            float ov[16]; float ss = 0.f;
#pragma unroll
            for (int q = 0; q < 4; ++q) { const f32x4 v = *(LAS const f32x4*)(Ol + r * LDO + (16 * part + 4 * q) * 4); ov[4 * q] = v[0]; ov[4 * q + 1] = v[1]; ov[4 * q + 2] = v[2]; ov[4 * q + 3] = v[3]; }
#pragma unroll
            for (int e = 0; e < 16; ++e) ss += ov[e] * ov[e];
            ss += __shfl_xor(ss, 1); ss += __shfl_xor(ss, 2); ss += __shfl_xor(ss, 4);
            const float rstd = rsqrtf(ss * (1.f / 128.f) + RMS_EPS);
            const char* zp = (const char*)(P.PB + ((size_t)b * TP + t0) * BINM + 8192 + hv * 128) + (unsigned)((r * BINM + 16 * part) * 2);
            const u32x4 z0 = *(const u32x4*)zp, z1 = *(const u32x4*)(zp + 16);
            const float* nw = P.norm_w + 16 * part;
            u32x4 y0, y1;
#pragma unroll
            for (int e = 0; e < 4; ++e) {
                y0[e] = pk2(ov[2 * e] * rstd * nw[2 * e] * silu_f(bflo(z0[e])), ov[2 * e + 1] * rstd * nw[2 * e + 1] * silu_f(bfhi(z0[e])));
                y1[e] = pk2(ov[8 + 2 * e] * rstd * nw[8 + 2 * e] * silu_f(bflo(z1[e])), ov[8 + 2 * e + 1] * rstd * nw[8 + 2 * e + 1] * silu_f(bfhi(z1[e])));
            }
            char* yp = (char*)(P.YB + ((size_t)b * TP + t0) * 4096 + hv * 128) + (unsigned)((r * 4096 + 16 * part) * 2);
            *(u32x4*)yp = y0; *(u32x4*)(yp + 16) = y1;
        }
        __syncthreads();
    }
    {
        float* sp = P.ssm_p + ((size_t)b * 32 + hv) * 16384;
#pragma unroll
        for (int i = 0; i < 16; ++i) {
            const int r = 32 * kb + crow(i, h);
            sp[r * 128 + 32 * c0 + l32] = S0[i]; sp[r * 128 + 32 * (c0 + 1) + l32] = S1[i];
        }
    }
    __syncthreads();
}

DI void bsample_unit(const Frame& F, int su, const BPtrs& P) {
    const int b = su >> 5, hv = su & 31, hq = hv >> 1;
    const int tid = F.tid, lane = F.lane, w = F.wave, dv = tid & 127, qd = tid >> 7;
    LAS float* raw = (LAS float*)F.lds;
    LAS float* qv = raw + 1536; LAS float* kv = qv + 512; LAS float* vv = kv + 512;
    LAS float* part = vv + 512;
    LAS float* ov = part + 512;
    LAS float* scal = ov + 512;
    float s[32];
    {
        const float* s0 = P.ssm0 + ((size_t)b * 32 + hv) * 16384 + (32 * qd) * 128 + dv;
#pragma unroll
        for (int i = 0; i < 32; ++i) s[i] = s0[i * 128];
    }
    if (tid < 384) {
        const int which = tid >> 7, d = tid & 127;
        const int col = which == 0 ? hq * 128 + d : which == 1 ? 2048 + hq * 128 + d : 4096 + hv * 128 + d;
        float full[7];
#pragma unroll
        for (int r = 0; r < 3; ++r) full[r] = P.conv0[((size_t)b * 3 + r) * 8192 + col];
#pragma unroll
        for (int t = 0; t < 4; ++t) full[3 + t] = P.PBS[(size_t)(b * 4 + t) * BIN + col];
        const float w0 = P.conv_w[col], w1 = P.conv_w[8192 + col], w2 = P.conv_w[2 * 8192 + col], w3 = P.conv_w[3 * 8192 + col];
#pragma unroll
        for (int t = 0; t < 4; ++t) raw[(which * 4 + t) * 128 + d] = silu_f(full[t] * w0 + full[t + 1] * w1 + full[t + 2] * w2 + full[t + 3] * w3);
#pragma unroll
        for (int r = 0; r < 3; ++r) P.conv_s[((size_t)b * 3 + r) * 8192 + col] = full[4 + r];
    }
    if (tid < 4) {
        const float braw = P.PBS[(size_t)(b * 4 + tid) * BIN + 12288 + hv], araw = P.PBS[(size_t)(b * 4 + tid) * BIN + 12320 + hv];
        scal[tid] = sigmoid_f(braw); scal[4 + tid] = __expf(-__expf(P.a_log[hv]) * softplus_f(araw + P.dt_bias[hv]));
    }
    __syncthreads();
    {
        const int which = w >> 2, t = w & 3;
        const float a0 = raw[(which * 4 + t) * 128 + lane], a1 = raw[(which * 4 + t) * 128 + 64 + lane];
        const float rn = rsqrtf(wave_sum(a0 * a0 + a1 * a1) + 1e-6f) * (which == 0 ? 0.08838834764831845f : 1.f);
        LAS float* dst = which == 0 ? qv : kv;
        dst[t * 128 + lane] = a0 * rn; dst[t * 128 + 64 + lane] = a1 * rn;
        vv[tid] = raw[1024 + tid];
    }
    __syncthreads();
    for (int t = 0; t < 4; ++t) {
        const float beta = scal[t], eg = scal[4 + t];
        float p = 0.f;
#pragma unroll
        for (int i = 0; i < 32; ++i) p += kv[t * 128 + 32 * qd + i] * s[i];
        part[qd * 128 + dv] = p;
        __syncthreads();
        const float kS = (part[dv] + part[128 + dv]) + (part[256 + dv] + part[384 + dv]);
        const float vt = vv[t * 128 + dv];
        float po = 0.f;
#pragma unroll
        for (int i = 0; i < 32; ++i) {
            const float kk = kv[t * 128 + 32 * qd + i];
            s[i] = eg * (s[i] - beta * kk * kS) + beta * kk * vt;
            po += s[i] * qv[t * 128 + 32 * qd + i];
        }
        __syncthreads();
        part[qd * 128 + dv] = po;
        __syncthreads();
        if (qd == 0) ov[t * 128 + dv] = (part[dv] + part[128 + dv]) + (part[256 + dv] + part[384 + dv]);
        __syncthreads();
    }
    if (w < 4) {
        const int t = w;
        const float o0 = ov[t * 128 + lane], o1 = ov[t * 128 + 64 + lane];
        const float rstd = rsqrtf(wave_sum(o0 * o0 + o1 * o1) * (1.f / 128.f) + RMS_EPS);
        const float* zp = P.PBS + (size_t)(b * 4 + t) * BIN + 8192 + hv * 128;
        bf16* yp = P.YB + (size_t)(MP + b * 4 + t) * 4096 + hv * 128;
        yp[lane] = (bf16)(pk2(o0 * rstd * P.norm_w[lane] * silu_f(zp[lane]), 0.f) & 0xffffu);
        yp[64 + lane] = (bf16)(pk2(o1 * rstd * P.norm_w[64 + lane] * silu_f(zp[64 + lane]), 0.f) & 0xffffu);
    }
    {
        float* so = P.ssm_s + ((size_t)b * 32 + hv) * 16384 + (32 * qd) * 128 + dv;
#pragma unroll
        for (int i = 0; i < 32; ++i) so[i * 128] = s[i];
    }
    __syncthreads();
}
struct CPtrs {
    const bf16* PC; const float* EC; const float* PCS; float* SS; bf16* YC;
    const float *conv_w, *conv_b, *dt_bias, *a_log, *dskip, *norm_w, *ssm0, *conv0;
    float *ssm_p, *ssm_s, *conv_p, *conv_s;
};
DI void c_scalars(const CPtrs& P, int b, int hd, int n, LAS float* dtL, LAS float* acsL, int lane) {
    const float dtr = P.EC[((size_t)b * TP + n * 64 + lane) * 64 + hd];
    const float dt = softplus_f(dtr + P.dt_bias[hd]);
    float a = -__expf(P.a_log[hd]) * dt;
#pragma unroll
    for (int o = 1; o < 64; o <<= 1) { const float v = __shfl_up(a, o); if (lane >= o) a += v; }
    dtL[lane] = dt; acsL[lane] = a;
}
DI void cchain_unit(const Frame& F, int cu, const CPtrs& P) {
    const int b = cu >> 6, hd = cu & 63, g = hd >> 3;
    const int lane = F.lane, w = F.wave, tid = F.tid, h = lane >> 5, l32 = lane & 31;
    constexpr int LDX = 144, LDB = 272, LDY = 272;
    LAS uchar* Xl = F.lds; LAS uchar* XDl = F.lds + 9216; LAS uchar* XWl = F.lds + 18432;
    LAS uchar* Bl = F.lds + 27648; LAS uchar* Cl = F.lds + 45056;
    LAS uchar* Gl = F.lds + 62464;
    LAS uchar* Hl = F.lds + 71680;
    LAS uchar* Yl = F.lds + 89088;
    LAS float* dtL = (LAS float*)(F.lds + 106496);
    LAS float* acsL = dtL + 128;
    const int nb = w & 3, pb = w >> 2;
    f32x16 hst = zero16();
    for (int i = tid; i < 64 * LDB / 4; i += 512) ((LAS unsigned*)Hl)[i] = 0u;
    if (w == 7) c_scalars(P, b, hd, 0, dtL, acsL, lane);
    const float dsk = P.dskip[hd];
    __syncthreads();
    for (int n = 0; n < 64; ++n) {
        const int t0 = n * 64, cur = n & 1;
        LAS const float* dtc = dtL + cur * 64; LAS const float* acs = acsL + cur * 64;
        const float alast = acs[63];
        for (int it = 0; it < 5; ++it) {
            const int id = tid + 512 * it, i = id / 40, ch = id - i * 40, t = t0 + i;
            const int col = ch < 8 ? 4096 + hd * 64 + 8 * ch : ch < 24 ? 8192 + g * 128 + 8 * (ch - 8) : 9216 + g * 128 + 8 * (ch - 24);
            const int cc = col - 4096;
            float y[8];
            { const f32x4 b0 = *(const f32x4*)(P.conv_b + cc), b1 = *(const f32x4*)(P.conv_b + cc + 4); y[0] = b0[0]; y[1] = b0[1]; y[2] = b0[2]; y[3] = b0[3]; y[4] = b1[0]; y[5] = b1[1]; y[6] = b1[2]; y[7] = b1[3]; }
#pragma unroll
            for (int jj = 0; jj < 4; ++jj) {
                const int tt = t - 3 + jj;
                u32x4 x = {0u, 0u, 0u, 0u};
                if (tt >= 0) x = *(const u32x4*)(P.PC + ((size_t)b * TP + tt) * CINM + col);
                const f32x4 w0 = *(const f32x4*)(P.conv_w + jj * 6144 + cc), w1 = *(const f32x4*)(P.conv_w + jj * 6144 + cc + 4);
                y[0] += bflo(x[0]) * w0[0]; y[1] += bfhi(x[0]) * w0[1]; y[2] += bflo(x[1]) * w0[2]; y[3] += bfhi(x[1]) * w0[3];
                y[4] += bflo(x[2]) * w1[0]; y[5] += bfhi(x[2]) * w1[1]; y[6] += bflo(x[3]) * w1[2]; y[7] += bfhi(x[3]) * w1[3];
            }
#pragma unroll
            for (int e = 0; e < 8; ++e) y[e] = silu_f(y[e]);
            u32x4 o; o.x = pk2(y[0], y[1]); o.y = pk2(y[2], y[3]); o.z = pk2(y[4], y[5]); o.w = pk2(y[6], y[7]);
            if (ch < 8) {
                const float d1 = dtc[i], d2 = d1 * __expf(alast - acs[i]);
                u32x4 o1, o2;
                o1.x = pk2(y[0] * d1, y[1] * d1); o1.y = pk2(y[2] * d1, y[3] * d1); o1.z = pk2(y[4] * d1, y[5] * d1); o1.w = pk2(y[6] * d1, y[7] * d1);
                o2.x = pk2(y[0] * d2, y[1] * d2); o2.y = pk2(y[2] * d2, y[3] * d2); o2.z = pk2(y[4] * d2, y[5] * d2); o2.w = pk2(y[6] * d2, y[7] * d2);
                *(LAS u32x4*)(Xl + i * LDX + ch * 16) = o; *(LAS u32x4*)(XDl + i * LDX + ch * 16) = o1; *(LAS u32x4*)(XWl + i * LDX + ch * 16) = o2;
            } else if (ch < 24) *(LAS u32x4*)(Bl + i * LDB + (ch - 8) * 16) = o;
            else *(LAS u32x4*)(Cl + i * LDB + (ch - 24) * 16) = o;
        }
        __syncthreads();
        f32x16 yacc = zero16();
        const int ti = (w >> 1) & 1, tq = w & 1;
        if (w >= 4) {
            if (!(ti == 0 && tq == 1)) {
                f32x16 cbt = mm_tile<false, false>(zero16(), Cl, LDB, 32 * ti, Bl, LDB, 32 * tq, 8, lane);
                const int j = 32 * tq + l32; const float aj = acs[j];
#pragma unroll
                for (int r = 0; r < 16; ++r) {
                    const int i = 32 * ti + crow(r, h);
                    const float v = (i >= j) ? cbt[r] * __expf(acs[i] - aj) : 0.f;
                    *(LAS bf16*)(Gl + i * LDX + j * 2) = (bf16)(pk2(v, 0.f) & 0xffffu);
                }
            } else {
#pragma unroll
                for (int r = 0; r < 16; ++r) *(LAS bf16*)(Gl + crow(r, h) * LDX + (32 + l32) * 2) = (bf16)0;
            }
        } else {
            yacc = mm_tile<false, false>(yacc, Cl, LDB, 32 * ti, Hl, LDB, 32 * tq, 8, lane);
#pragma unroll
            for (int r = 0; r < 16; ++r) yacc[r] *= __expf(acs[32 * ti + crow(r, h)]);
        }
        __syncthreads();
        if (w < 4) {
            yacc = mm_tile<false, true>(yacc, Gl, LDX, 32 * ti, XDl, LDX, 32 * tq, 4, lane);
#pragma unroll
            for (int r = 0; r < 16; ++r) *(LAS float*)(Yl + (32 * ti + crow(r, h)) * LDY + (32 * tq + l32) * 4) = yacc[r];
        }
        {
            const float el = __expf(alast);
#pragma unroll
            for (int r = 0; r < 16; ++r) hst[r] *= el;
            hst = mm_tile<true, true>(hst, Bl, LDB, 32 * nb, XWl, LDX, 32 * pb, 4, lane);
        }
        __syncthreads();
#pragma unroll
        for (int q = 0; q < 4; ++q) {
            f32x4 v = {hst[4 * q], hst[4 * q + 1], hst[4 * q + 2], hst[4 * q + 3]};
            *(LAS u32x2*)(Hl + (32 * pb + l32) * LDB + (32 * nb + 8 * q + 4 * h) * 2) = pk4(v);
        }
        if (w == 7 && n < 63) c_scalars(P, b, hd, n + 1, dtL + (cur ^ 1) * 64, acsL + (cur ^ 1) * 64, lane);
        {
            const int i = tid >> 3, part = tid & 7, t = t0 + i;
            const f32x4 ya = *(LAS const f32x4*)(Yl + i * LDY + (8 * part) * 4), yb = *(LAS const f32x4*)(Yl + i * LDY + (8 * part + 4) * 4);
            const u32x4 xv = *(LAS const u32x4*)(Xl + i * LDX + part * 16);
            const u32x4 zv = *(const u32x4*)(P.PC + ((size_t)b * TP + t) * CINM + hd * 64 + 8 * part);
            float y[8] = {ya[0], ya[1], ya[2], ya[3], yb[0], yb[1], yb[2], yb[3]};
            float ss = 0.f;
#pragma unroll
            for (int e = 0; e < 4; ++e) {
                y[2 * e] = (y[2 * e] + dsk * bflo(xv[e])) * silu_f(bflo(zv[e]));
                y[2 * e + 1] = (y[2 * e + 1] + dsk * bfhi(xv[e])) * silu_f(bfhi(zv[e]));
                ss += y[2 * e] * y[2 * e] + y[2 * e + 1] * y[2 * e + 1];
            }
            ss += __shfl_xor(ss, 1); ss += __shfl_xor(ss, 2); ss += __shfl_xor(ss, 4);
            if (part == 0) P.SS[((size_t)b * TP + t) * 64 + hd] = ss;
            u32x4 o; o.x = pk2(y[0], y[1]); o.y = pk2(y[2], y[3]); o.z = pk2(y[4], y[5]); o.w = pk2(y[6], y[7]);
            *(u32x4*)(P.YC + ((size_t)b * TP + t) * 4096 + hd * 64 + 8 * part) = o;
        }
        __syncthreads();
    }
    {
        float* sp = P.ssm_p + (((size_t)b * 64 + hd) * 64 + 32 * pb + l32) * 128 + 32 * nb + 4 * h;
#pragma unroll
        for (int q = 0; q < 4; ++q) { f32x4 v = {hst[4 * q], hst[4 * q + 1], hst[4 * q + 2], hst[4 * q + 3]}; *(f32x4*)(sp + 8 * q) = v; }
    }
    __syncthreads();
}

DI void csample_unit(const Frame& F, int su, const CPtrs& P) {
    const int b = su >> 3, g = su & 7;
    const int tid = F.tid, lane = F.lane, w = F.wave, hd = g * 8 + w;
    LAS float* xs = (LAS float*)F.lds;
    LAS float* Bs = xs + 2048; LAS float* Cs = Bs + 512;
    LAS float* ys = Cs + 512;
    for (int c = tid; c < 768; c += 512) {
        const int cc = c < 512 ? g * 512 + c : c < 640 ? 4096 + g * 128 + (c - 512) : 5120 + g * 128 + (c - 640);
        float full[7];
#pragma unroll
        for (int r = 0; r < 3; ++r) full[r] = P.conv0[((size_t)b * 3 + r) * 6144 + cc];
#pragma unroll
        for (int t = 0; t < 4; ++t) full[3 + t] = P.PCS[(size_t)(b * 4 + t) * CIN + 4096 + cc];
        const float w0 = P.conv_w[cc], w1 = P.conv_w[6144 + cc], w2 = P.conv_w[2 * 6144 + cc], w3 = P.conv_w[3 * 6144 + cc], cb = P.conv_b[cc];
#pragma unroll
        for (int t = 0; t < 4; ++t) {
            const float v = silu_f(full[t] * w0 + full[t + 1] * w1 + full[t + 2] * w2 + full[t + 3] * w3 + cb);
            if (c < 512) xs[t * 512 + c]= v; else if (c < 640) Bs[t * 128 + (c - 512)] = v; else Cs[t * 128 + (c - 640)] = v;
        }
#pragma unroll
        for (int r = 0; r < 3; ++r) P.conv_s[((size_t)b * 3 + r) * 6144 + cc] = full[4 + r];
    }
    __syncthreads();
    float dt[4], dA[4];
    {
        const float a = -__expf(P.a_log[hd]), db = P.dt_bias[hd];
#pragma unroll
        for (int t = 0; t < 4; ++t) { dt[t] = softplus_f(P.PCS[(size_t)(b * 4 + t) * CIN + 10240 + hd] + db); dA[t] = __expf(dt[t] * a); }
    }
    const float dsk = P.dskip[hd];
#pragma unroll 1
    for (int ph = 0; ph < 2; ++ph) {
        float hs[32][2];
        const float* h0 = P.ssm0 + (((size_t)b * 64 + hd) * 64 + 32 * ph) * 128 + lane;
#pragma unroll
        for (int pi = 0; pi < 32; ++pi) { hs[pi][0] = h0[pi * 128]; hs[pi][1] = h0[pi * 128 + 64]; }
#pragma unroll 1
        for (int t = 0; t < 4; ++t) {
            const float b0 = Bs[t * 128 + lane], b1 = Bs[t * 128 + 64 + lane], c0 = Cs[t * 128 + lane], c1 = Cs[t * 128 + 64 + lane];
#pragma unroll
            for (int pi = 0; pi < 32; ++pi) {
                const float x = xs[t * 512 + w * 64 + 32 * ph + pi], dx = dt[t] * x;
                hs[pi][0] = hs[pi][0] * dA[t] + dx * b0; hs[pi][1] = hs[pi][1] * dA[t] + dx * b1;
                const float yv = wave_sum(hs[pi][0] * c0 + hs[pi][1] * c1);
                if (lane == 0) ys[t * 512 + w * 64 + 32 * ph + pi] = yv + dsk * x;
            }
        }
        float* ho = P.ssm_s + (((size_t)b * 64 + hd) * 64 + 32 * ph) * 128 + lane;
#pragma unroll
        for (int pi = 0; pi < 32; ++pi) { ho[pi * 128] = hs[pi][0]; ho[pi * 128 + 64] = hs[pi][1]; }
    }
    __syncthreads();
    if (w < 4) {
        const int t = w;
        const float* zp = P.PCS + (size_t)(b * 4 + t) * CIN + g * 512 + 8 * lane;
        float y[8]; float ss = 0.f;
#pragma unroll
        for (int e = 0; e < 8; ++e) { y[e] = ys[t * 512 + 8 * lane + e] * silu_f(zp[e]); ss += y[e] * y[e]; }
        const float rstd = rsqrtf(wave_sum(ss) * (1.f / 512.f) + RMS_EPS);
        const float* nw = P.norm_w + g * 512 + 8 * lane;
        u32x4 o; o.x = pk2(y[0] * rstd * nw[0], y[1] * rstd * nw[1]); o.y = pk2(y[2] * rstd * nw[2], y[3] * rstd * nw[3]);
        o.z = pk2(y[4] * rstd * nw[4], y[5] * rstd * nw[5]); o.w = pk2(y[6] * rstd * nw[6], y[7] * rstd * nw[7]);
        *(u32x4*)(P.YC + (size_t)(MP + b * 4 + t) * 4096 + g * 512 + 8 * lane) = o;
    }
    __syncthreads();
}
DI void cnorm_phase(const Frame& F, const CPtrs& P) {
    for (int row = F.gw; row < MP; row += F.NGW) {
        const float* ss = P.SS + (size_t)row * 64;
#pragma unroll
        for (int k = 0; k < 8; ++k) {
            const f32x4 s0 = *(const f32x4*)(ss + 8 * k), s1 = *(const f32x4*)(ss + 8 * k + 4);
            const float rstd = rsqrtf(((s0[0] + s0[1]) + (s0[2] + s0[3]) + (s1[0] + s1[1]) + (s1[2] + s1[3])) * (1.f / 512.f) + RMS_EPS);
            bf16* yp = P.YC + (size_t)row * 4096 + 8 * (F.lane + 64 * k);
            const float* nw = P.norm_w + 8 * (F.lane + 64 * k);
            const u32x4 v = *(const u32x4*)yp; const f32x4 n0 = *(const f32x4*)nw, n1 = *(const f32x4*)(nw + 4);
            u32x4 o; o.x = pk2(bflo(v[0]) * rstd * n0[0], bfhi(v[0]) * rstd * n0[1]); o.y = pk2(bflo(v[1]) * rstd * n0[2], bfhi(v[1]) * rstd * n0[3]);
            o.z = pk2(bflo(v[2]) * rstd * n1[0], bfhi(v[2]) * rstd * n1[1]); o.w = pk2(bflo(v[3]) * rstd * n1[2], bfhi(v[3]) * rstd * n1[3]);
            *(u32x4*)yp = o;
        }
    }
}
template <class Fn>
DI void run_gemm(const Frame& F, const bf16* A, const bf16* Bt, int N, int K, const Fn& f) {
    pg8::Gemm g{A, Bt, MP, N, K}; pg8::StaticOrder S; S.init(MP, N, F.G, F.bid);
    EpiWrap<Fn> E{f};
    pg8::gemm_phase<EpiWrap<Fn>, pg8::StaticOrder, true, true>(F.lds, g, S, E, F.tid);
}
#define SKINNY_LOOP(u, count) for (int u = (F.G - 1 - F.bid); u < (count); u += F.G)
#define SIDE_LOOP(u, count, nres) for (int _ns = (F.G > (nres) ? F.G - (nres) : F.G), u = ((F.G - 1 - F.bid) < _ns ? (F.G - 1 - F.bid) : (count)); u < (count); u += _ns)

enum { PH_PRO = 0, PH_GU, PH_DN, PH_LN, PH_AQKV, PH_ATT, PH_AO, PH_BIN, PH_BPREP, PH_BCHAIN, PH_BOUT, PH_CIN, PH_CCHAIN, PH_CNORM, PH_COUT, PH_N };

DI void fill_b(BPtrs& P, const Args& args) {
    uchar* ws = args.ws;
    P.PB = (const bf16*)(ws + MB_PB); P.EB = (const float*)(ws + MB_EB); P.PBS = (const float*)(ws + MB_PBS);
    P.WG = (bf16*)(ws + MB_WG); P.UG = (bf16*)(ws + MB_UG); P.QG = (bf16*)(ws + MB_QG); P.KG = (bf16*)(ws + MB_KG); P.QKG = (bf16*)(ws + MB_QKG);
    P.GCG = (float*)(ws + MB_GCG); P.YB = (bf16*)(ws + MB_YB);
    P.conv_w = args.in[18]; P.a_log = args.in[19]; P.dt_bias = args.in[20]; P.norm_w = args.in[21]; P.ssm0 = args.in[5]; P.conv0 = args.in[6];
    P.ssm_p = args.out + O_BSSMP; P.ssm_s = args.out + O_BSSMS; P.conv_p = args.out + O_BCONVP; P.conv_s = args.out + O_BCONVS;
}
DI void fill_c(CPtrs& P, const Args& args) {
    uchar* ws = args.ws;
    P.PC = (const bf16*)(ws + MC_PC); P.EC = (const float*)(ws + MC_EC); P.PCS = (const float*)(ws + MC_PCS); P.SS = (float*)(ws + MC_SS); P.YC = (bf16*)(ws + MC_YC);
    P.conv_w = args.in[24]; P.conv_b = args.in[25]; P.dt_bias = args.in[26]; P.a_log = args.in[27]; P.dskip = args.in[28]; P.norm_w = args.in[29];
    P.ssm0 = args.in[7]; P.conv0 = args.in[8];
    P.ssm_p = args.out + O_CSSMP; P.ssm_s = args.out + O_CSSMS; P.conv_p = args.out + O_CCONVP; P.conv_s = args.out + O_CCONVS;
}
template <int PH>
DI void phase_body(const Frame& F, const Args& args, int hl, int zsi, int j) {
    uchar* ws = args.ws;
    float* X = args.out; bf16* XB = (bf16*)(ws + WS_XB); float* ZP = (float*)(ws + WS_ZP); bf16* HB = (bf16*)(ws + WS_H);
    float* ZS = (float*)(ws + WS_ZS + (size_t)zsi * ZS_ONE);
    if constexpr (PH == PH_PRO) prologue(F, args);
    if constexpr (PH == PH_GU) {
        const bf16* Wgu = (const bf16*)(ws + WS_W + (size_t)hl * FFN_BYTES);
        FSwiglu f{HB}; run_gemm(F, XB, Wgu, NGU, DM, f);
        SKINNY_LOOP(u, NGU / 64) skinny_unit<2>(F, XB, DM, MP, Wgu, DM, 64 * u, 0, DM, f);
    }
    if constexpr (PH == PH_DN) {
        const bf16* Wdn = (const bf16*)(ws + WS_W + (size_t)hl * FFN_BYTES + GU_BYTES);
        FResid f{X, ZP, 0, 0.5f, 0, 1}; run_gemm(F, HB, Wdn, DM, DFF, f);
        SKINNY_LOOP(u, 256) { const int ft = u >> 2, ks = u & 3; FResid fs{X, ZS, MP, 0.5f, 1, ks == 0}; skinny_unit<1>(F, HB, DFF, MP, Wdn, DFF, 32 * ft, ks * (DFF / 4), DFF / 4, fs); }
    }
    if constexpr (PH == PH_LN) ln_phase(F, ZP, ZS, args.in[9] + (size_t)zsi * DM, args.in[10] + (size_t)zsi * DM, X, XB);
    if constexpr (PH == PH_AQKV || PH == PH_ATT || PH == PH_AO) {
        const bf16* Wq = (const bf16*)(ws + WS_WA + (size_t)j * A_BYTES); const bf16* Wo = (const bf16*)(ws + WS_WA + (size_t)j * A_BYTES + AQ_BYTES);
        bf16* QKV = (bf16*)(ws + MA_QKV); float* QKVS = (float*)(ws + MA_QKVS); bf16* OG = (bf16*)(ws + MA_OG); float* LSE = (float*)(ws + MA_LSE); bf16* OA = (bf16*)(ws + MA_O);
        if constexpr (PH == PH_AQKV) {
            FQkv f; f.QKV = QKV; f.QKVS = QKVS; f.rope = (const float*)(ws + WS_ROPE); f.j = j;
            f.out = args.out;
            run_gemm(F, XB, Wq, AQKV, DM, f);
            SKINNY_LOOP(u, AQKV / 64) skinny_unit<2>(F, XB, DM, MP, Wq, DM, 64 * u, 0, DM, f);
        }
        if constexpr (PH == PH_ATT) {
            for (int u = F.bid; u < 128; u += F.G) attn_prompt_unit(F, u, QKV, OG, LSE, OA);
            SIDE_LOOP(u, 256, 128) attn_sample_unit(F, u, QKVS, args.in[2], args.in[3], args.in[4], j, OA);
        }
        if constexpr (PH == PH_AO) {
            FResid f{X, ZP, 0, 1.f, 0, 1}; run_gemm(F, OA, Wo, DM, 1024, f);
            SKINNY_LOOP(u, 256) { const int ft = u >> 2, ks = u & 3; FResid fs{X, ZS, MP, 1.f, 1, ks == 0}; skinny_unit<1>(F, OA, 1024, MP, Wo, 1024, 32 * ft, ks * 256, 256, fs); }
        }
    }
    if constexpr (PH == PH_BIN || PH == PH_BPREP || PH == PH_BCHAIN || PH == PH_BOUT) {
        const bf16* Wi = (const bf16*)(ws + WS_WB); const bf16* Wo = (const bf16*)(ws + WS_WB + BI_BYTES);
        BPtrs P; fill_b(P, args);
        if constexpr (PH == PH_BIN) {
            FBf16 f{(bf16*)(ws + MB_PB), BINM}; run_gemm(F, XB, Wi, BINM, DM, f);
            FF32 fe{(float*)(ws + MB_EB), 64, 0, BINM};
            SKINNY_LOOP(u, 256) skinny_unit<2>(F, XB, DM, 32 * u, Wi, DM, BINM, 0, DM, fe);
            FF32 fs{(float*)(ws + MB_PBS), BIN, MP, 0};
            SKINNY_LOOP(u, BIN / 64) skinny_unit<2>(F, XB, DM, MP, Wi, DM, 64 * u, 0, DM, fs);
        }
        if constexpr (PH == PH_BPREP) {
            for (int u = F.bid; u < 2048; u += F.G) bprep_unit(F, u, P);
            for (int i = F.gw * 64 + F.lane; i < 2 * 3 * 8192; i += F.NGW * 64) { const int b = i / 24576, r = (i / 8192) % 3, c = i & 8191; P.conv_p[i] = bf2f(P.PB[((size_t)b * TP + TP - 3 + r) * BINM + c]); }
        }
        if constexpr (PH == PH_BCHAIN) {
            for (int u = F.bid; u < 64; u += F.G) bchain_unit(F, u, P);
            SIDE_LOOP(u, 256, 64) bsample_unit(F, u, P);
        }
        if constexpr (PH == PH_BOUT) {
            FResid f{X, ZP, 0, 1.f, 0, 1}; run_gemm(F, P.YB, Wo, DM, 4096, f);
            SKINNY_LOOP(u, 256) { const int ft = u >> 2, ks = u & 3; FResid fs{X, ZS, MP, 1.f, 1, ks == 0}; skinny_unit<1>(F, P.YB, 4096, MP, Wo, 4096, 32 * ft, ks * 1024, 1024, fs); }
        }
    }
    if constexpr (PH == PH_CIN || PH == PH_CCHAIN || PH == PH_CNORM || PH == PH_COUT) {
        const bf16* Wi = (const bf16*)(ws + WS_WC); const bf16* Wo = (const bf16*)(ws + WS_WC + CI_BYTES);
        CPtrs P; fill_c(P, args);
        if constexpr (PH == PH_CIN) {
            FBf16 f{(bf16*)(ws + MC_PC), CINM}; run_gemm(F, XB, Wi, CINM, DM, f);
            FF32 fe{(float*)(ws + MC_EC), 64, 0, CINM};
            SKINNY_LOOP(u, 256) skinny_unit<2>(F, XB, DM, 32 * u, Wi, DM, CINM, 0, DM, fe);
            FF32 fs{(float*)(ws + MC_PCS), CIN, MP, 0};
            SKINNY_LOOP(u, CIN / 64) skinny_unit<2>(F, XB, DM, MP, Wi, DM, 64 * u, 0, DM, fs);
        }
        if constexpr (PH == PH_CCHAIN) {
            for (int u = F.bid; u < 128; u += F.G) cchain_unit(F, u, P);
            SIDE_LOOP(u, 64, 128) csample_unit(F, u, P);
            for (int i = F.gw * 64 + F.lane; i < 2 * 3 * 6144; i += F.NGW * 64) { const int b = i / 18432, r = (i / 6144) % 3, c = i % 6144; P.conv_p[i] = bf2f(P.PC[((size_t)b * TP + TP - 3 + r) * CINM + 4096 + c]); }
        }
        if constexpr (PH == PH_CNORM) cnorm_phase(F, P);
        if constexpr (PH == PH_COUT) {
            FResid f{X, ZP, 0, 1.f, 0, 1}; run_gemm(F, P.YC, Wo, DM, 4096, f);
            SKINNY_LOOP(u, 256) { const int ft = u >> 2, ks = u & 3; FResid fs{X, ZS, MP, 1.f, 1, ks == 0}; skinny_unit<1>(F, P.YC, 4096, MP, Wo, 4096, 32 * ft, ks * 1024, 1024, fs); }
        }
    }
}
DI void make_frame(Frame& F, unsigned char* lds_raw) {
    F.lds = (LAS uchar*)lds_raw;
    F.tid = threadIdx.x; F.lane = F.tid & 63; F.wave = __builtin_amdgcn_readfirstlane(F.tid >> 6);
    F.G = gridDim.x; F.bid = blockIdx.x; F.gw = F.bid * NWAVES + F.wave; F.NGW = F.G * NWAVES;
}
#if MK_MULTI
template <int PH>
__global__ void __launch_bounds__(NWAVES * 64, 2) mk_phase(Args args, int hl, int zsi, int j) {
    extern __shared__ __attribute__((aligned(16))) unsigned char lds_raw[];
    Frame F; make_frame(F, lds_raw);
    phase_body<PH>(F, args, hl, zsi, j);
}
#endif

static void fill_args(Args& a, void* const* d_in, void* d_out, void* d_ws) {
    for (int i = 0; i < 31; ++i) a.in[i] = (const float*)d_in[i];
    a.out = (float*)d_out; a.ws = (unsigned char*)d_ws;
    unsigned char* ws = (unsigned char*)d_ws;
    int nd = 0, items = 0;
    auto add = [&](const float* src, size_t dst_off, int K, int N, int mode) { a.wd[nd].src = src; a.wd[nd].dst = (bf16*)(ws + dst_off); a.wd[nd].K = K; a.wd[nd].N = N; a.wd[nd].mode = mode; a.wd[nd].item0 = items; items += (K / 64) * (N / 64); ++nd; };
    for (int L = 0; L < 4; ++L)
        for (int wh = 0; wh < 2; ++wh) {
            const int hl = 2 * L + wh;
            add(a.in[wh ? 13 : 11] + (size_t)L * DM * NGU, WS_W + (size_t)hl * FFN_BYTES, DM, NGU, 1);
            add(a.in[wh ? 14 : 12] + (size_t)L * DFF * DM, WS_W + (size_t)hl * FFN_BYTES + GU_BYTES, DFF, DM, 0);
        }
    for (int j = 0; j < 2; ++j) { add(a.in[15] + (size_t)j * DM * AQKV, WS_WA + (size_t)j * A_BYTES, DM, AQKV, 0); add(a.in[16] + (size_t)j * 1024 * DM, WS_WA + (size_t)j * A_BYTES + AQ_BYTES, 1024, DM, 0); }
    add(a.in[17], WS_WB, DM, BIN, 0); add(a.in[22], WS_WB + BI_BYTES, 4096, DM, 0);
    add(a.in[23], WS_WC, DM, CIN, 0); add(a.in[30], WS_WC + CI_BYTES, 4096, DM, 0);
    a.nitems = items; a.pad = 0;
}
#if MK_MULTI
template <int PH> static void launch_phase(const Args& a, int grid, hipStream_t stream, int hl, int zsi, int j) {
    static bool attr = false;
    if (!attr) { (void)hipFuncSetAttribute((const void*)mk_phase<PH>, hipFuncAttributeMaxDynamicSharedMemorySize, LDS_BYTES); attr = true; }
    hipLaunchKernelGGL(mk_phase<PH>, dim3(grid), dim3(NWAVES * 64), LDS_BYTES, stream, a, hl, zsi, j);
}
extern "C" void kernel_launch(void* const* d_in, const int* in_sizes, int n_in, void* d_out, int out_size, void* d_ws, size_t ws_size, hipStream_t stream) {
    static int grid = 0;
    if (grid == 0) {
        if (n_in != 31 || (size_t)out_size != O_END || ws_size < WS_END) {
            fprintf(stderr, "kernel_launch: expected 31 inputs, out %zu floats, ws >= %zu bytes; got n_in %d out %d ws %zu; nothing launched\n", (size_t)O_END, (size_t)WS_END, n_in, out_size, ws_size);
            grid = -1; return;
        }
        int dev = 0, cus = 0;
        if (hipGetDevice(&dev) != hipSuccess || hipDeviceGetAttribute(&cus, hipDeviceAttributeMultiprocessorCount, dev) != hipSuccess) { grid = -1; return; }
        grid = cus;
    }
    if (grid < 0) return;
    Args a{}; fill_args(a, d_in, d_out, d_ws);
    launch_phase<PH_PRO>(a, grid, stream, 0, 0, 0);
    for (int hl = 0; hl < 8; ++hl) {
        const int layer = hl >> 1, which = hl & 1, zf = 3 * layer + 2 * which, zm = 3 * layer + 1;
        launch_phase<PH_GU>(a, grid, stream, hl, zf, 0);
        launch_phase<PH_DN>(a, grid, stream, hl, zf, 0);
        launch_phase<PH_LN>(a, grid, stream, hl, zf, 0);
        if (which == 1) continue;
        if (layer == 0 || layer == 3) {
            const int j = layer == 0 ? 0 : 1;
            launch_phase<PH_AQKV>(a, grid, stream, hl, zm, j); launch_phase<PH_ATT>(a, grid, stream, hl, zm, j); launch_phase<PH_AO>(a, grid, stream, hl, zm, j);
        } else if (layer == 1) {
            launch_phase<PH_BIN>(a, grid, stream, hl, zm, 0); launch_phase<PH_BPREP>(a, grid, stream, hl, zm, 0); launch_phase<PH_BCHAIN>(a, grid, stream, hl, zm, 0); launch_phase<PH_BOUT>(a, grid, stream, hl, zm, 0);
        } else {
            launch_phase<PH_CIN>(a, grid, stream, hl, zm, 0); launch_phase<PH_CCHAIN>(a, grid, stream, hl, zm, 0); launch_phase<PH_CNORM>(a, grid, stream, hl, zm, 0); launch_phase<PH_COUT>(a, grid, stream, hl, zm, 0);
        }
        launch_phase<PH_LN>(a, grid, stream, hl, zm, 0);
    }
    const hipError_t le = hipPeekAtLastError();
    if (le != hipSuccess) fprintf(stderr, "kernel_launch: launch failed: %s\n", hipGetErrorName(le));
}
#endif
#if !MK_MULTI
DI void launder_frame(Frame& F) {
    int t_ = F.tid, l_ = F.lane, w_ = F.wave, g_ = F.G, b_ = F.bid; unsigned la_ = (unsigned)(size_t)F.lds;
    asm volatile("" : "+v"(t_), "+v"(l_)); asm volatile("" : "+s"(w_), "+s"(g_), "+s"(b_), "+s"(la_));
    F.tid = t_; F.lane = l_; F.wave = w_; F.G = g_; F.bid = b_; F.gw = b_ * NWAVES + w_; F.NGW = g_ * NWAVES; F.lds = (LAS uchar*)(size_t)la_;
}
__global__ void __launch_bounds__(NWAVES * 64, 2) mk_fwd(Args args) {
    extern __shared__ __attribute__((aligned(16))) unsigned char lds_raw[];
    Frame F; make_frame(F, lds_raw);
    volatile LAS unsigned* MISC = (volatile LAS unsigned*)(F.lds + MISC_OFF);
    for (int u = F.tid; u < (LDS_BYTES - MISC_OFF) / 4; u += NWAVES * 64) ((LAS unsigned*)(F.lds + MISC_OFF))[u] = 0u;
    __syncthreads();
    XcdBarrier bar = xcd_barrier_post((unsigned*)(args.ws + WS_CTL) + CW_BAR, MISC + 8);
#define RUN(PH, hl, zsi, j) do { asm volatile("; MARK_PHASE %0 %1" :: "i"(PH), "i"(zsi)); launder_frame(F); phase_body<PH>(F, args, hl, zsi, j); xcd_barrier(bar); } while (0)
#define FFN(hl, zsi) RUN(PH_GU, hl, zsi, 0); RUN(PH_DN, hl, zsi, 0); RUN(PH_LN, hl, zsi, 0)
#define MIXA(zsi, j) RUN(PH_AQKV, 0, zsi, j); RUN(PH_ATT, 0, zsi, j); RUN(PH_AO, 0, zsi, j); RUN(PH_LN, 0, zsi, 0)
#define MIXB(zsi) RUN(PH_BIN, 0, zsi, 0); RUN(PH_BPREP, 0, zsi, 0); RUN(PH_BCHAIN, 0, zsi, 0); RUN(PH_BOUT, 0, zsi, 0); RUN(PH_LN, 0, zsi, 0)
#define MIXC(zsi) RUN(PH_CIN, 0, zsi, 0); RUN(PH_CCHAIN, 0, zsi, 0); RUN(PH_CNORM, 0, zsi, 0); RUN(PH_COUT, 0, zsi, 0); RUN(PH_LN, 0, zsi, 0)
    RUN(PH_PRO, 0, 0, 0);
    FFN(0, 0); MIXA(1, 0); FFN(1, 2);
    FFN(2, 3); MIXB(4);    FFN(3, 5);
    FFN(4, 6); MIXC(7);    FFN(5, 8);
    FFN(6, 9); MIXA(10, 1); FFN(7, 11);
}
extern "C" void kernel_launch(void* const* d_in, const int* in_sizes, int n_in, void* d_out, int out_size, void* d_ws, size_t ws_size, hipStream_t stream) {
    static int grid = 0;
    if (grid == 0) {
        if (n_in != 31 || (size_t)out_size != O_END || ws_size < WS_END) {
            fprintf(stderr, "kernel_launch: expected 31 inputs, out %zu floats, ws >= %zu bytes; got n_in %d out %d ws %zu; nothing launched\n", (size_t)O_END, (size_t)WS_END, n_in, out_size, ws_size);
            grid = -1; return;
        }
        int dev = 0, cus = 0, per_cu = 0;
        if (hipGetDevice(&dev) != hipSuccess || hipDeviceGetAttribute(&cus, hipDeviceAttributeMultiprocessorCount, dev) != hipSuccess) { grid = -1; return; }
        if (hipFuncSetAttribute((const void*)mk_fwd, hipFuncAttributeMaxDynamicSharedMemorySize, LDS_BYTES) != hipSuccess) { fprintf(stderr, "kernel_launch: hipFuncSetAttribute failed\n"); grid = -1; return; }
        if (hipOccupancyMaxActiveBlocksPerMultiprocessor(&per_cu, (const void*)mk_fwd, NWAVES * 64, LDS_BYTES) != hipSuccess || per_cu < 1)
            fprintf(stderr, "kernel_launch: note: occupancy query reports %d workgroups per CU\n", per_cu);
        (void)hipGetLastError();
        grid = cus;
    }
    if (grid < 0) return;
    if (hipMemsetAsync((char*)d_ws + WS_CTL, 0, CTL_ZERO_BYTES, stream) != hipSuccess) { fprintf(stderr, "kernel_launch: memset failed\n"); return; }
    Args a{}; fill_args(a, d_in, d_out, d_ws);
    hipLaunchKernelGGL(mk_fwd, dim3(grid), dim3(NWAVES * 64), LDS_BYTES, stream, a);
    const hipError_t le = hipPeekAtLastError();
    if (le != hipSuccess) fprintf(stderr, "kernel_launch: launch failed: %s\n", hipGetErrorName(le));
}
#endif
```

Measured before the change: 8.844 ms.

## Overlap weight conversion and cache copies with phases; add Mamba conv pre-phase

Weight fp32->bf16 conversion and the sliding-window cache copy move out of the prologue. They are spread as background work onto idle workgroups during later phases (GU side loops, attention, delta chain, SSD chain), so each weight is converted just before it is needed. A new CPRE phase precomputes the SSD causal conv+SiLU and the dt/cumulative-decay scalars into workspace, which removes redundant per-chunk conv work in the chain. The delta chain now prefetches the next chunk's operands into registers, the MFMA k-loop is unrolled, and a debug macro for duplicating phases is added. The cost is an extra grid barrier, more workspace traffic, higher register pressure, and correctness that depends on the slot ordering lining up with when each weight is first used.

```diff
diff --git a/kernel.hip b/kernel.hip
--- a/kernel.hip
+++ b/kernel.hip
@@ -4,6 +4,7 @@
 #ifndef MK_MULTI
 #define MK_MULTI 0
 #endif
+#define DUP_PH -1
 namespace pg8 {
 #define PG8_LAS __attribute__((address_space(3)))
 typedef unsigned short bf16_t;
@@ -220,7 +221,7 @@
     MB_QKG = MB_KG + (size_t)MP * 16 * 128 * 2, MB_GCG = MB_QKG + (size_t)2 * 32 * 64 * 64 * 64 * 2, MB_YB = MB_GCG + (size_t)MP * 32 * 4,
     MB_END = MB_YB + (size_t)MALL * 4096 * 2;
 constexpr size_t MC_PC = WS_MIX, MC_EC = MC_PC + (size_t)MP * CINM * 2, MC_PCS = MC_EC + (size_t)MP * 64 * 4, MC_SS = MC_PCS + (size_t)MS * CIN * 4,
-    MC_YC = MC_SS + (size_t)MP * 64 * 4, MC_END = MC_YC + (size_t)MALL * 4096 * 2;
+    MC_YC = MC_SS + (size_t)MP * 64 * 4, MC_ACS = MC_YC + (size_t)MALL * 4096 * 2, MC_XBC = MC_ACS + (size_t)MP * 64 * 4, MC_END = MC_XBC + (size_t)MP * 6144 * 2;
 constexpr size_t WS_END = (MB_END > MA_END ? (MB_END > MC_END ? MB_END : MC_END) : (MA_END > MC_END ? MA_END : MC_END));
 static_assert(MA_QKVS % 256 == 0 && MA_OG % 256 == 0 && MA_O % 256 == 0 && MB_EB % 256 == 0 && MB_WG % 256 == 0 && MB_YB % 256 == 0 && MC_YC % 256 == 0 && WS_MIX % 256 == 0, "alignment");
 
@@ -230,7 +231,7 @@
 
 struct WDesc { const float* src; bf16* dst; int K, N, mode, item0; };
 constexpr int NWD = 24;
-struct Args { const float* in[31]; float* out; unsigned char* ws; WDesc wd[NWD]; int nitems; int pad; };
+struct Args { const float* in[31]; float* out; unsigned char* ws; WDesc wd[NWD]; int slot[6][2]; int nitems; int pad; };
 
 struct Frame {
     LAS uchar* lds;
@@ -454,7 +455,7 @@
     for (int i = 0; i < 16; ++i) z[i] = 0.f; return z; }
 template <bool A_KX, bool B_KX>
 DI f32x16 mm_tile(f32x16 acc, LAS const uchar* A, int lda, int am0, LAS const uchar* B, int ldb, int bn0, int ksteps, int lane) {
-#pragma unroll 1
+#pragma unroll 4
     for (int s = 0; s < ksteps; ++s) {
         const bf16x8 a = A_KX ? frag_kx(A, lda, am0, 16 * s, lane) : frag_xk(A, lda, am0, 16 * s, lane);
         const bf16x8 b = B_KX ? frag_kx(B, ldb, bn0, 16 * s, lane) : frag_xk(B, ldb, bn0, 16 * s, lane);
@@ -487,22 +488,41 @@
     }
     asm volatile("s_waitcnt lgkmcnt(0)" ::: "memory");
 }
-DI void prologue(const Frame& F, const Args& a) {
-    uchar* ws = a.ws;
+DI void convert_items(const Frame& F, const Args& a, int i0, int i1, int gw, int ngw) {
     LAS float* scr = (LAS float*)(F.lds + F.wave * 16640);
-    for (int it = F.gw; it < a.nitems; it += F.NGW) {
+    for (int it = i0 + gw; it < i1; it += ngw) {
         int m = 0;
 #pragma unroll 1
         for (int q = 1; q < NWD; ++q) if (it >= a.wd[q].item0) m = q;
         tr_item(a.wd[m], it - a.wd[m].item0, scr, F.lane);
     }
+}
+constexpr int CC_PER0 = 124 * 512, CC_PER1 = 508 * 512, CC_PER2 = 2044 * 512, CC_T0 = 16 * CC_PER0, CC_T1 = CC_T0 + 16 * CC_PER1, CC_TOT = CC_T1 + 16 * CC_PER2;
+DI void cache_copy(const Args& a, int f0, int f1, int gt, int nt) {
+    for (int i = f0 + gt; i < f1; i += nt) {
+        const int g = i < CC_T0 ? 0 : i < CC_T1 ? 1 : 2;
+        const int li = i - (g == 0 ? 0 : g == 1 ? CC_T0 : CC_T1), per = g == 0 ? CC_PER0 : g == 1 ? CC_PER1 : CC_PER2, wb = 128 << (2 * g);
+        const int blk = li / per, o = li - blk * per;
+        const float* src = g == 0 ? a.in[2] : g == 1 ? a.in[3] : a.in[4];
+        float* dst = a.out + (g == 0 ? O_A128S : g == 1 ? O_A512S : O_A2048S);
+        const size_t base = (size_t)blk * wb * 2048;
+        *(f32x4*)(dst + base + (size_t)o * 4) = *(const f32x4*)(src + base + 8192 + (size_t)o * 4);
+    }
+}
+DI void bg_slot(const Frame& F, const Args& a, int k, int first) {
+    if (F.bid < first || F.G <= first) return;
+    convert_items(F, a, a.slot[k][0], a.slot[k][1], (F.bid - first) * NWAVES + F.wave, (F.G - first) * NWAVES);
+}
+DI void prologue(const Frame& F, const Args& a) {
+    uchar* ws = a.ws;
+    convert_items(F, a, a.slot[0][0], a.slot[0][1], F.gw, F.NGW);
     const int gt = F.gw * 64 + F.lane, NT = F.NGW * 64;
     {
         float* rope = (float*)(ws + WS_ROPE);
         for (int i = gt; i < 4100 * 16; i += NT) {
             const int pidx = i >> 4, f = i & 15;
             const int pos = pidx < TP ? pidx : PASTLEN + (pidx - TP);
-            const float inv = exp2f(-(float)f * (18.931568569324174f / 16.f));
+            const float inv = (float)exp2(-(double)f * (18.931568569324174 / 16.0));
             const float ang = (float)pos * inv;
             const double rev = (double)ang * 0.15915494309189535;
             const float fr = (float)(rev - floor(rev));
@@ -517,20 +537,6 @@
             const size_t e = (size_t)i * 4;
             const f32x4 v = e < (size_t)MP * DM ? *(const f32x4*)(a.in[0] + e) : *(const f32x4*)(a.in[1] + (e - (size_t)MP * DM));
             *(f32x4*)(X + e) = v; *(u32x2*)(XB + e) = pk4(v);
-        }
-    }
-    {
-        const size_t outs_off[3] = {O_A128S, O_A512S, O_A2048S};
-#pragma unroll
-        for (int g = 0; g < 3; ++g) {
-            const int wb = 128 << (2 * g);
-            const int per = (wb - 4) * 2048 / 4, tot = 16 * per;
-            const float* src = a.in[2 + g]; float* dst = a.out + outs_off[g];
-            for (int i = gt; i < tot; i += NT) {
-                const int blk = i / per, o = i - blk * per;
-                const size_t base = (size_t)blk * wb * 2048;
-                *(f32x4*)(dst + base + (size_t)o * 4) = *(const f32x4*)(src + base + 8192 + (size_t)o * 4);
-            }
         }
     }
 }
@@ -847,7 +853,7 @@
 }
 DI void bchain_unit(const Frame& F, int cu, const BPtrs& P) {
     const int b = cu >> 5, hv = cu & 31, hq = hv >> 1;
-    const int lane = F.lane, w = F.wave, tid = F.tid, h = lane >> 5, l32 = lane & 31;
+    const int lane = F.lane, w = F.wave, tid_ = F.tid, tid = tid_, h = lane >> 5, l32 = lane & 31;
     constexpr int LD = 272, LDQ = 144, LDO = 528;
     LAS uchar* Wl = F.lds; LAS uchar* Ql = F.lds + 17408; LAS uchar* Kl = F.lds + 34816; LAS uchar* QKl = F.lds + 52224;
     LAS uchar* Sb = F.lds + 61440; LAS uchar* VNl = F.lds + 96256; LAS uchar* VNd = F.lds + 113664;
@@ -860,31 +866,47 @@
     f32x16 S0 = zero16(), S1 = zero16();
     for (int i = tid; i < 128 * LD / 4; i += 512) ((LAS unsigned*)Sb)[i] = 0u;
     const int ti = w >> 2, tc = w & 3;
+    u32x4 pw[2], pq[2], pk[2], pqk; float pg = 0.f;
+    {
+#pragma unroll
+        for (int k = 0; k < 2; ++k) { const unsigned go = (unsigned)((tid + 512 * k) * 16); pw[k] = ldg<u32x4>(wg, go); pq[k] = ldg<u32x4>(qg, go); pk[k] = ldg<u32x4>(kg, go); }
+        pqk = ldg<u32x4>(qkg, (unsigned)(tid * 16));
+        if (tid < 64) pg = ldg<float>(gcg, (unsigned)(tid * 4));
+    }
 #pragma unroll 1
     for (int n = 0; n < 64; ++n) {
         const int t0 = n * 64;
-        {
-            const char* wgn = (const char*)(wg + (size_t)t0 * 128); const char* qgn = (const char*)(qg + (size_t)t0 * 128); const char* kgn = (const char*)(kg + (size_t)t0 * 128);
-#pragma unroll
-            for (int k = 0; k < 2; ++k) {
-                const int cid = tid + 512 * k, r = cid >> 4, ch = cid & 15; const unsigned go = (unsigned)(cid * 16);
-                *(LAS u32x4*)(Wl + r * LD + ch * 16) = *(const u32x4*)(wgn + go);
-                *(LAS u32x4*)(Ql + r * LD + ch * 16) = *(const u32x4*)(qgn + go);
-                *(LAS u32x4*)(Kl + r * LD + ch * 16) = *(const u32x4*)(kgn + go);
-            }
-            { const int r = tid >> 3, ch = tid & 7; *(LAS u32x4*)(QKl + r * LDQ + ch * 16) = *(const u32x4*)((const char*)(qkg + (size_t)n * 4096) + (unsigned)(tid * 16)); }
-        }
-        if (tid < 64) { const float g = gcg[t0 + tid]; gcL[tid] = g; egL[tid] = __expf(g); }
+        int tid = tid_; asm volatile("" : "+v"(tid));
+        const int lane = tid & 63, h = lane >> 5, l32 = lane & 31;
+#pragma unroll
+        for (int k = 0; k < 2; ++k) {
+            const int cid = tid + 512 * k, r = cid >> 4, ch = cid & 15;
+            *(LAS u32x4*)(Wl + r * LD + ch * 16) = pw[k]; *(LAS u32x4*)(Ql + r * LD + ch * 16) = pq[k]; *(LAS u32x4*)(Kl + r * LD + ch * 16) = pk[k];
+        }
+        { const int r = tid >> 3, ch = tid & 7; *(LAS u32x4*)(QKl + r * LDQ + ch * 16) = pqk; }
+        if (tid < 64) { gcL[tid] = pg; egL[tid] = __expf(pg); }
         __syncthreads();
+        if (n < 63) {
+            const unsigned nx = (unsigned)((t0 + 64) * 256);
+#pragma unroll
+            for (int k = 0; k < 2; ++k) { const unsigned go = nx + (unsigned)((tid + 512 * k) * 16); pw[k] = ldg<u32x4>(wg, go); pq[k] = ldg<u32x4>(qg, go); pk[k] = ldg<u32x4>(kg, go); }
+            pqk = ldg<u32x4>(qkg, (unsigned)((n + 1) * 8192 + tid * 16));
+            if (tid < 64) pg = ldg<float>(gcg, (unsigned)((t0 + 64 + tid) * 4));
+        }
         const float glast = gcL[63];
-        f32x16 vn = mm_tile<false, true>(zero16(), Wl, LD, 32 * ti, Sb, LD, 32 * tc, 8, lane);
+        float uu[16];
         {
             const char* upb = (const char*)(ug + (size_t)(t0 + 32 * ti) * 128 + 32 * tc);
             const unsigned uo = (unsigned)((4 * h * 128 + l32) * 2);
 #pragma unroll
+            for (int i = 0; i < 16; ++i) uu[i] = bf2f(*(const bf16*)(upb + uo + (unsigned)(((i & 3) + 8 * (i >> 2)) * 256)));
+        }
+        f32x16 vn = mm_tile<false, true>(zero16(), Wl, LD, 32 * ti, Sb, LD, 32 * tc, 8, lane);
+        {
+#pragma unroll
             for (int i = 0; i < 16; ++i) {
                 const int r = crow(i, h);
-                const float v = bf2f(*(const bf16*)(upb + uo + (unsigned)(((i & 3) + 8 * (i >> 2)) * 256))) - vn[i];
+                const float v = uu[i] - vn[i];
                 const float vd = v * __expf(glast - gcL[32 * ti + r]);
                 *(LAS bf16*)(VNl + (32 * ti + r) * LD + (32 * tc + l32) * 2) = (bf16)(pk2(v, 0.f) & 0xffffu);
                 *(LAS bf16*)(VNd + (32 * ti + r) * LD + (32 * tc + l32) * 2) = (bf16)(pk2(vd, 0.f) & 0xffffu);
@@ -901,6 +923,12 @@
             for (int i = 0; i < 16; ++i) { S0[i] *= el; S1[i] *= el; }
             S0 = mm_tile<true, true>(S0, Kl, LD, 32 * kb, VNd, LD, 32 * c0, 4, lane);
             S1 = mm_tile<true, true>(S1, Kl, LD, 32 * kb, VNd, LD, 32 * (c0 + 1), 4, lane);
+        }
+        u32x4 z0, z1;
+        {
+            const int r = tid >> 3, part = tid & 7;
+            const char* zp = (const char*)(P.PB + ((size_t)b * TP + t0) * BINM + 8192 + hv * 128) + (unsigned)((r * BINM + 16 * part) * 2);
+            z0 = *(const u32x4*)zp; z1 = *(const u32x4*)(zp + 16);
         }
         __syncthreads();
 #pragma unroll
@@ -920,9 +948,9 @@
             for (int e = 0; e < 16; ++e) ss += ov[e] * ov[e];
             ss += __shfl_xor(ss, 1); ss += __shfl_xor(ss, 2); ss += __shfl_xor(ss, 4);
             const float rstd = rsqrtf(ss * (1.f / 128.f) + RMS_EPS);
-            const char* zp = (const char*)(P.PB + ((size_t)b * TP + t0) * BINM + 8192 + hv * 128) + (unsigned)((r * BINM + 16 * part) * 2);
-            const u32x4 z0 = *(const u32x4*)zp, z1 = *(const u32x4*)(zp + 16);
-            const float* nw = P.norm_w + 16 * part;
+            float nw[16];
+#pragma unroll
+            for (int q = 0; q < 4; ++q) { const f32x4 nv = ldg<f32x4>(P.norm_w, (unsigned)((16 * part + 4 * q) * 4)); nw[4 * q] = nv[0]; nw[4 * q + 1] = nv[1]; nw[4 * q + 2] = nv[2]; nw[4 * q + 3] = nv[3]; }
             u32x4 y0, y1;
 #pragma unroll
             for (int e = 0; e < 4; ++e) {
@@ -1026,17 +1054,59 @@
     __syncthreads();
 }
 struct CPtrs {
-    const bf16* PC; const float* EC; const float* PCS; float* SS; bf16* YC;
+    const bf16* PC; const float* EC; const float* PCS; float* DT; float* ACS; bf16* XBC; bf16* YC;
     const float *conv_w, *conv_b, *dt_bias, *a_log, *dskip, *norm_w, *ssm0, *conv0;
     float *ssm_p, *ssm_s, *conv_p, *conv_s;
 };
-DI void c_scalars(const CPtrs& P, int b, int hd, int n, LAS float* dtL, LAS float* acsL, int lane) {
-    const float dtr = P.EC[((size_t)b * TP + n * 64 + lane) * 64 + hd];
-    const float dt = softplus_f(dtr + P.dt_bias[hd]);
-    float a = -__expf(P.a_log[hd]) * dt;
-#pragma unroll
-    for (int o = 1; o < 64; o <<= 1) { const float v = __shfl_up(a, o); if (lane >= o) a += v; }
-    dtL[lane] = dt; acsL[lane] = a;
+DI void cpre_phase(const Frame& F, const CPtrs& P) {
+    const int lane = F.lane;
+    for (int it = F.gw; it < 1536 + 128; it += F.NGW) {
+        if (it < 1536) {
+            const int b = it / 768, cg = (it / 64) % 12, rb = it & 63, cc = cg * 512 + 8 * lane, t0 = rb * 64;
+            float wt[4][8], bs[8];
+#pragma unroll
+            for (int jj = 0; jj < 4; ++jj) { const f32x4 w0 = ldg<f32x4>(P.conv_w, (unsigned)((jj * 6144 + cc) * 4)), w1 = ldg<f32x4>(P.conv_w, (unsigned)((jj * 6144 + cc + 4) * 4));
+                wt[jj][0] = w0[0]; wt[jj][1] = w0[1]; wt[jj][2] = w0[2]; wt[jj][3] = w0[3]; wt[jj][4] = w1[0]; wt[jj][5] = w1[1]; wt[jj][6] = w1[2]; wt[jj][7] = w1[3]; }
+            { const f32x4 b0 = ldg<f32x4>(P.conv_b, (unsigned)(cc * 4)), b1 = ldg<f32x4>(P.conv_b, (unsigned)((cc + 4) * 4)); bs[0] = b0[0]; bs[1] = b0[1]; bs[2] = b0[2]; bs[3] = b0[3]; bs[4] = b1[0]; bs[5] = b1[1]; bs[6] = b1[2]; bs[7] = b1[3]; }
+            const unsigned src0 = (unsigned)(((b * TP + t0) * CINM + 4096 + cc) * 2), dst0 = (unsigned)(((b * TP + t0) * 6144 + cc) * 2);
+            u32x4 r[11];
+#pragma unroll
+            for (int q = 0; q < 3; ++q) { r[q] = (u32x4){0u, 0u, 0u, 0u}; if (t0 > 0) r[q] = ldg<u32x4>(P.PC, src0 - (unsigned)((3 - q) * CINM * 2)); }
+#pragma unroll 1
+            for (int blk = 0; blk < 8; ++blk) {
+#pragma unroll
+                for (int q = 0; q < 8; ++q) r[3 + q] = ldg<u32x4>(P.PC, src0 + (unsigned)((blk * 8 + q) * CINM * 2));
+#pragma unroll
+                for (int q = 0; q < 8; ++q) {
+                    float y[8];
+#pragma unroll
+                    for (int e = 0; e < 8; ++e) y[e] = bs[e];
+#pragma unroll
+                    for (int jj = 0; jj < 4; ++jj) {
+                        const u32x4 x = r[q + jj];
+                        y[0] += bflo(x[0]) * wt[jj][0]; y[1] += bfhi(x[0]) * wt[jj][1]; y[2] += bflo(x[1]) * wt[jj][2]; y[3] += bfhi(x[1]) * wt[jj][3];
+                        y[4] += bflo(x[2]) * wt[jj][4]; y[5] += bfhi(x[2]) * wt[jj][5]; y[6] += bflo(x[3]) * wt[jj][6]; y[7] += bfhi(x[3]) * wt[jj][7];
+                    }
+#pragma unroll
+                    for (int e = 0; e < 8; ++e) y[e] = silu_f(y[e]);
+                    u32x4 o; o.x = pk2(y[0], y[1]); o.y = pk2(y[2], y[3]); o.z = pk2(y[4], y[5]); o.w = pk2(y[6], y[7]);
+                    stg<u32x4>(P.XBC, dst0 + (unsigned)((blk * 8 + q) * 6144 * 2), o);
+                }
+                r[0] = r[8]; r[1] = r[9]; r[2] = r[10];
+            }
+        } else {
+            const int id = it - 1536, b = id >> 6, n = id & 63;
+            const float a = -__expf(P.a_log[lane]), db = P.dt_bias[lane];
+            float acc = 0.f;
+            const unsigned o0 = (unsigned)(((b * TP + n * 64) * 64 + lane) * 4);
+#pragma unroll 8
+            for (int t = 0; t < 64; ++t) {
+                const float dt = softplus_f(ldg<float>(P.EC, o0 + t * 256) + db);
+                acc += dt * a;
+                stg<float>(P.DT, o0 + t * 256, dt); stg<float>(P.ACS, o0 + t * 256, acc);
+            }
+        }
+    }
 }
 DI void cchain_unit(const Frame& F, int cu, const CPtrs& P) {
     const int b = cu >> 6, hd = cu & 63, g = hd >> 3;
@@ -1052,41 +1122,42 @@
     const int nb = w & 3, pb = w >> 2;
     f32x16 hst = zero16();
     for (int i = tid; i < 64 * LDB / 4; i += 512) ((LAS unsigned*)Hl)[i] = 0u;
-    if (w == 7) c_scalars(P, b, hd, 0, dtL, acsL, lane);
+    unsigned soff[5]; int srow[5], sch[5];
+#pragma unroll
+    for (int it = 0; it < 5; ++it) {
+        const int id = tid + 512 * it, i = id / 40, ch = id - i * 40;
+        const int c8 = ch < 8 ? hd * 64 + 8 * ch : ch < 24 ? 4096 + g * 128 + 8 * (ch - 8) : 5120 + g * 128 + 8 * (ch - 24);
+        srow[it] = i; sch[it] = ch; soff[it] = (unsigned)(((b * TP + i) * 6144 + c8) * 2);
+    }
+    u32x4 pre[5];
+#pragma unroll
+    for (int it = 0; it < 5; ++it) pre[it] = ldg<u32x4>(P.XBC, soff[it]);
+    const unsigned sc0 = (unsigned)(((b * TP) * 64 + hd) * 4);
+    if (w == 7) { dtL[lane] = ldg<float>(P.DT, sc0 + lane * 256); acsL[lane] = ldg<float>(P.ACS, sc0 + lane * 256); }
     const float dsk = P.dskip[hd];
     __syncthreads();
+#pragma unroll 1
     for (int n = 0; n < 64; ++n) {
         const int t0 = n * 64, cur = n & 1;
         LAS const float* dtc = dtL + cur * 64; LAS const float* acs = acsL + cur * 64;
         const float alast = acs[63];
+#pragma unroll
         for (int it = 0; it < 5; ++it) {
-            const int id = tid + 512 * it, i = id / 40, ch = id - i * 40, t = t0 + i;
-            const int col = ch < 8 ? 4096 + hd * 64 + 8 * ch : ch < 24 ? 8192 + g * 128 + 8 * (ch - 8) : 9216 + g * 128 + 8 * (ch - 24);
-            const int cc = col - 4096;
-            float y[8];
-            { const f32x4 b0 = *(const f32x4*)(P.conv_b + cc), b1 = *(const f32x4*)(P.conv_b + cc + 4); y[0] = b0[0]; y[1] = b0[1]; y[2] = b0[2]; y[3] = b0[3]; y[4] = b1[0]; y[5] = b1[1]; y[6] = b1[2]; y[7] = b1[3]; }
-#pragma unroll
-            for (int jj = 0; jj < 4; ++jj) {
-                const int tt = t - 3 + jj;
-                u32x4 x = {0u, 0u, 0u, 0u};
-                if (tt >= 0) x = *(const u32x4*)(P.PC + ((size_t)b * TP + tt) * CINM + col);
-                const f32x4 w0 = *(const f32x4*)(P.conv_w + jj * 6144 + cc), w1 = *(const f32x4*)(P.conv_w + jj * 6144 + cc + 4);
-                y[0] += bflo(x[0]) * w0[0]; y[1] += bfhi(x[0]) * w0[1]; y[2] += bflo(x[1]) * w0[2]; y[3] += bfhi(x[1]) * w0[3];
-                y[4] += bflo(x[2]) * w1[0]; y[5] += bfhi(x[2]) * w1[1]; y[6] += bflo(x[3]) * w1[2]; y[7] += bfhi(x[3]) * w1[3];
-            }
-#pragma unroll
-            for (int e = 0; e < 8; ++e) y[e] = silu_f(y[e]);
-            u32x4 o; o.x = pk2(y[0], y[1]); o.y = pk2(y[2], y[3]); o.z = pk2(y[4], y[5]); o.w = pk2(y[6], y[7]);
+            const int i = srow[it], ch = sch[it]; const u32x4 o = pre[it];
             if (ch < 8) {
                 const float d1 = dtc[i], d2 = d1 * __expf(alast - acs[i]);
                 u32x4 o1, o2;
-                o1.x = pk2(y[0] * d1, y[1] * d1); o1.y = pk2(y[2] * d1, y[3] * d1); o1.z = pk2(y[4] * d1, y[5] * d1); o1.w = pk2(y[6] * d1, y[7] * d1);
-                o2.x = pk2(y[0] * d2, y[1] * d2); o2.y = pk2(y[2] * d2, y[3] * d2); o2.z = pk2(y[4] * d2, y[5] * d2); o2.w = pk2(y[6] * d2, y[7] * d2);
+#pragma unroll
+                for (int e = 0; e < 4; ++e) { const float lo = bflo(o[e]), hi = bfhi(o[e]); o1[e] = pk2(lo * d1, hi * d1); o2[e] = pk2(lo * d2, hi * d2); }
                 *(LAS u32x4*)(Xl + i * LDX + ch * 16) = o; *(LAS u32x4*)(XDl + i * LDX + ch * 16) = o1; *(LAS u32x4*)(XWl + i * LDX + ch * 16) = o2;
             } else if (ch < 24) *(LAS u32x4*)(Bl + i * LDB + (ch - 8) * 16) = o;
             else *(LAS u32x4*)(Cl + i * LDB + (ch - 24) * 16) = o;
         }
         __syncthreads();
+        if (n < 63) {
+#pragma unroll
+            for (int it = 0; it < 5; ++it) pre[it] = ldg<u32x4>(P.XBC, soff[it] + (unsigned)((t0 + 64) * 6144 * 2));
+        }
         f32x16 yacc = zero16();
         const int ti = (w >> 1) & 1, tq = w & 1;
         if (w >= 4) {
@@ -1126,24 +1197,15 @@
             f32x4 v = {hst[4 * q], hst[4 * q + 1], hst[4 * q + 2], hst[4 * q + 3]};
             *(LAS u32x2*)(Hl + (32 * pb + l32) * LDB + (32 * nb + 8 * q + 4 * h) * 2) = pk4(v);
         }
-        if (w == 7 && n < 63) c_scalars(P, b, hd, n + 1, dtL + (cur ^ 1) * 64, acsL + (cur ^ 1) * 64, lane);
+        if (w == 7 && n < 63) { dtL[(cur ^ 1) * 64 + lane] = ldg<float>(P.DT, sc0 + (unsigned)((t0 + 64 + lane) * 256)); acsL[(cur ^ 1) * 64 + lane] = ldg<float>(P.ACS, sc0 + (unsigned)((t0 + 64 + lane) * 256)); }
         {
-            const int i = tid >> 3, part = tid & 7, t = t0 + i;
+            const int i = tid >> 3, part = tid & 7;
             const f32x4 ya = *(LAS const f32x4*)(Yl + i * LDY + (8 * part) * 4), yb = *(LAS const f32x4*)(Yl + i * LDY + (8 * part + 4) * 4);
             const u32x4 xv = *(LAS const u32x4*)(Xl + i * LDX + part * 16);
-            const u32x4 zv = *(const u32x4*)(P.PC + ((size_t)b * TP + t) * CINM + hd * 64 + 8 * part);
-            float y[8] = {ya[0], ya[1], ya[2], ya[3], yb[0], yb[1], yb[2], yb[3]};
-            float ss = 0.f;
-#pragma unroll
-            for (int e = 0; e < 4; ++e) {
-                y[2 * e] = (y[2 * e] + dsk * bflo(xv[e])) * silu_f(bflo(zv[e]));
-                y[2 * e + 1] = (y[2 * e + 1] + dsk * bfhi(xv[e])) * silu_f(bfhi(zv[e]));
-                ss += y[2 * e] * y[2 * e] + y[2 * e + 1] * y[2 * e + 1];
-            }
-            ss += __shfl_xor(ss, 1); ss += __shfl_xor(ss, 2); ss += __shfl_xor(ss, 4);
-            if (part == 0) P.SS[((size_t)b * TP + t) * 64 + hd] = ss;
-            u32x4 o; o.x = pk2(y[0], y[1]); o.y = pk2(y[2], y[3]); o.z = pk2(y[4], y[5]); o.w = pk2(y[6], y[7]);
-            *(u32x4*)(P.YC + ((size_t)b * TP + t) * 4096 + hd * 64 + 8 * part) = o;
+            u32x4 o;
+            o.x = pk2(ya[0] + dsk * bflo(xv[0]), ya[1] + dsk * bfhi(xv[0])); o.y = pk2(ya[2] + dsk * bflo(xv[1]), ya[3] + dsk * bfhi(xv[1]));
+            o.z = pk2(yb[0] + dsk * bflo(xv[2]), yb[1] + dsk * bfhi(xv[2])); o.w = pk2(yb[2] + dsk * bflo(xv[3]), yb[3] + dsk * bfhi(xv[3]));
+            stg<u32x4>(P.YC, (unsigned)((((b * TP + t0 + i) * 4096) + hd * 64 + 8 * part) * 2), o);
         }
         __syncthreads();
     }
@@ -1223,17 +1285,18 @@
 }
 DI void cnorm_phase(const Frame& F, const CPtrs& P) {
     for (int row = F.gw; row < MP; row += F.NGW) {
-        const float* ss = P.SS + (size_t)row * 64;
 #pragma unroll
         for (int k = 0; k < 8; ++k) {
-            const f32x4 s0 = *(const f32x4*)(ss + 8 * k), s1 = *(const f32x4*)(ss + 8 * k + 4);
-            const float rstd = rsqrtf(((s0[0] + s0[1]) + (s0[2] + s0[3]) + (s1[0] + s1[1]) + (s1[2] + s1[3])) * (1.f / 512.f) + RMS_EPS);
-            bf16* yp = P.YC + (size_t)row * 4096 + 8 * (F.lane + 64 * k);
-            const float* nw = P.norm_w + 8 * (F.lane + 64 * k);
-            const u32x4 v = *(const u32x4*)yp; const f32x4 n0 = *(const f32x4*)nw, n1 = *(const f32x4*)(nw + 4);
-            u32x4 o; o.x = pk2(bflo(v[0]) * rstd * n0[0], bfhi(v[0]) * rstd * n0[1]); o.y = pk2(bflo(v[1]) * rstd * n0[2], bfhi(v[1]) * rstd * n0[3]);
-            o.z = pk2(bflo(v[2]) * rstd * n1[0], bfhi(v[2]) * rstd * n1[1]); o.w = pk2(bflo(v[3]) * rstd * n1[2], bfhi(v[3]) * rstd * n1[3]);
-            *(u32x4*)yp = o;
+            const int ch = 8 * (F.lane + 64 * k);
+            const u32x4 v = ldg<u32x4>(P.YC, (unsigned)((row * 4096 + ch) * 2)), z = ldg<u32x4>(P.PC, (unsigned)((row * CINM + ch) * 2));
+            const f32x4 n0 = ldg<f32x4>(P.norm_w, (unsigned)(ch * 4)), n1 = ldg<f32x4>(P.norm_w, (unsigned)((ch + 4) * 4));
+            float y[8]; float ss = 0.f;
+#pragma unroll
+            for (int e = 0; e < 4; ++e) { y[2 * e] = bflo(v[e]) * silu_f(bflo(z[e])); y[2 * e + 1] = bfhi(v[e]) * silu_f(bfhi(z[e])); ss += y[2 * e] * y[2 * e] + y[2 * e + 1] * y[2 * e + 1]; }
+            const float rstd = rsqrtf(wave_sum(ss) * (1.f / 512.f) + RMS_EPS);
+            u32x4 o; o.x = pk2(y[0] * rstd * n0[0], y[1] * rstd * n0[1]); o.y = pk2(y[2] * rstd * n0[2], y[3] * rstd * n0[3]);
+            o.z = pk2(y[4] * rstd * n1[0], y[5] * rstd * n1[1]); o.w = pk2(y[6] * rstd * n1[2], y[7] * rstd * n1[3]);
+            stg<u32x4>(P.YC, (unsigned)((row * 4096 + ch) * 2), o);
         }
     }
 }
@@ -1246,7 +1309,7 @@
 #define SKINNY_LOOP(u, count) for (int u = (F.G - 1 - F.bid); u < (count); u += F.G)
 #define SIDE_LOOP(u, count, nres) for (int _ns = (F.G > (nres) ? F.G - (nres) : F.G), u = ((F.G - 1 - F.bid) < _ns ? (F.G - 1 - F.bid) : (count)); u < (count); u += _ns)
 
-enum { PH_PRO = 0, PH_GU, PH_DN, PH_LN, PH_AQKV, PH_ATT, PH_AO, PH_BIN, PH_BPREP, PH_BCHAIN, PH_BOUT, PH_CIN, PH_CCHAIN, PH_CNORM, PH_COUT, PH_N };
+enum { PH_PRO = 0, PH_GU, PH_DN, PH_LN, PH_AQKV, PH_ATT, PH_AO, PH_BIN, PH_BPREP, PH_BCHAIN, PH_BOUT, PH_CIN, PH_CCHAIN, PH_CNORM, PH_COUT, PH_CPRE, PH_N };
 
 DI void fill_b(BPtrs& P, const Args& args) {
     uchar* ws = args.ws;
@@ -1258,7 +1321,7 @@
 }
 DI void fill_c(CPtrs& P, const Args& args) {
     uchar* ws = args.ws;
-    P.PC = (const bf16*)(ws + MC_PC); P.EC = (const float*)(ws + MC_EC); P.PCS = (const float*)(ws + MC_PCS); P.SS = (float*)(ws + MC_SS); P.YC = (bf16*)(ws + MC_YC);
+    P.PC = (const bf16*)(ws + MC_PC); P.EC = (const float*)(ws + MC_EC); P.PCS = (const float*)(ws + MC_PCS); P.DT = (float*)(ws + MC_SS); P.ACS = (float*)(ws + MC_ACS); P.XBC = (bf16*)(ws + MC_XBC); P.YC = (bf16*)(ws + MC_YC);
     P.conv_w = args.in[24]; P.conv_b = args.in[25]; P.dt_bias = args.in[26]; P.a_log = args.in[27]; P.dskip = args.in[28]; P.norm_w = args.in[29];
     P.ssm0 = args.in[7]; P.conv0 = args.in[8];
     P.ssm_p = args.out + O_CSSMP; P.ssm_s = args.out + O_CSSMS; P.conv_p = args.out + O_CCONVP; P.conv_s = args.out + O_CCONVS;
@@ -1272,7 +1335,9 @@
     if constexpr (PH == PH_GU) {
         const bf16* Wgu = (const bf16*)(ws + WS_W + (size_t)hl * FFN_BYTES);
         FSwiglu f{HB}; run_gemm(F, XB, Wgu, NGU, DM, f);
-        SKINNY_LOOP(u, NGU / 64) skinny_unit<2>(F, XB, DM, MP, Wgu, DM, 64 * u, 0, DM, f);
+        SIDE_LOOP(u, NGU / 64, 128) skinny_unit<2>(F, XB, DM, MP, Wgu, DM, 64 * u, 0, DM, f);
+        if (hl == 1) bg_slot(F, args, 2, 128);
+        if (hl == 2) bg_slot(F, args, 3, 128);
     }
     if constexpr (PH == PH_DN) {
         const bf16* Wdn = (const bf16*)(ws + WS_W + (size_t)hl * FFN_BYTES + GU_BYTES);
@@ -1287,11 +1352,12 @@
             FQkv f; f.QKV = QKV; f.QKVS = QKVS; f.rope = (const float*)(ws + WS_ROPE); f.j = j;
             f.out = args.out;
             run_gemm(F, XB, Wq, AQKV, DM, f);
-            SKINNY_LOOP(u, AQKV / 64) skinny_unit<2>(F, XB, DM, MP, Wq, DM, 64 * u, 0, DM, f);
+            SIDE_LOOP(u, AQKV / 64, 128) skinny_unit<2>(F, XB, DM, MP, Wq, DM, 64 * u, 0, DM, f);
         }
         if constexpr (PH == PH_ATT) {
             for (int u = F.bid; u < 128; u += F.G) attn_prompt_unit(F, u, QKV, OG, LSE, OA);
             SIDE_LOOP(u, 256, 128) attn_sample_unit(F, u, QKVS, args.in[2], args.in[3], args.in[4], j, OA);
+            if (j == 0) bg_slot(F, args, 1, 128);
         }
         if constexpr (PH == PH_AO) {
             FResid f{X, ZP, 0, 1.f, 0, 1}; run_gemm(F, OA, Wo, DM, 1024, f);
@@ -1315,13 +1381,15 @@
         if constexpr (PH == PH_BCHAIN) {
             for (int u = F.bid; u < 64; u += F.G) bchain_unit(F, u, P);
             SIDE_LOOP(u, 256, 64) bsample_unit(F, u, P);
+            bg_slot(F, args, 4, 64);
+            if (F.bid >= 64 && F.G > 64) cache_copy(args, 0, args.slot[5][0], (F.bid - 64) * 512 + F.tid, (F.G - 64) * 512);
         }
         if constexpr (PH == PH_BOUT) {
             FResid f{X, ZP, 0, 1.f, 0, 1}; run_gemm(F, P.YB, Wo, DM, 4096, f);
             SKINNY_LOOP(u, 256) { const int ft = u >> 2, ks = u & 3; FResid fs{X, ZS, MP, 1.f, 1, ks == 0}; skinny_unit<1>(F, P.YB, 4096, MP, Wo, 4096, 32 * ft, ks * 1024, 1024, fs); }
         }
     }
-    if constexpr (PH == PH_CIN || PH == PH_CCHAIN || PH == PH_CNORM || PH == PH_COUT) {
+    if constexpr (PH == PH_CIN || PH == PH_CCHAIN || PH == PH_CNORM || PH == PH_COUT || PH == PH_CPRE) {
         const bf16* Wi = (const bf16*)(ws + WS_WC); const bf16* Wo = (const bf16*)(ws + WS_WC + CI_BYTES);
         CPtrs P; fill_c(P, args);
         if constexpr (PH == PH_CIN) {
@@ -1334,8 +1402,10 @@
         if constexpr (PH == PH_CCHAIN) {
             for (int u = F.bid; u < 128; u += F.G) cchain_unit(F, u, P);
             SIDE_LOOP(u, 64, 128) csample_unit(F, u, P);
+            if (F.bid >= 128 && F.G > 128) cache_copy(args, args.slot[5][0], CC_TOT, (F.bid - 128) * 512 + F.tid, (F.G - 128) * 512);
             for (int i = F.gw * 64 + F.lane; i < 2 * 3 * 6144; i += F.NGW * 64) { const int b = i / 18432, r = (i / 6144) % 3, c = i % 6144; P.conv_p[i] = bf2f(P.PC[((size_t)b * TP + TP - 3 + r) * CINM + 4096 + c]); }
         }
+        if constexpr (PH == PH_CPRE) cpre_phase(F, P);
         if constexpr (PH == PH_CNORM) cnorm_phase(F, P);
         if constexpr (PH == PH_COUT) {
             FResid f{X, ZP, 0, 1.f, 0, 1}; run_gemm(F, P.YC, Wo, DM, 4096, f);
@@ -1363,15 +1433,16 @@
     unsigned char* ws = (unsigned char*)d_ws;
     int nd = 0, items = 0;
     auto add = [&](const float* src, size_t dst_off, int K, int N, int mode) { a.wd[nd].src = src; a.wd[nd].dst = (bf16*)(ws + dst_off); a.wd[nd].K = K; a.wd[nd].N = N; a.wd[nd].mode = mode; a.wd[nd].item0 = items; items += (K / 64) * (N / 64); ++nd; };
-    for (int L = 0; L < 4; ++L)
-        for (int wh = 0; wh < 2; ++wh) {
-            const int hl = 2 * L + wh;
-            add(a.in[wh ? 13 : 11] + (size_t)L * DM * NGU, WS_W + (size_t)hl * FFN_BYTES, DM, NGU, 1);
-            add(a.in[wh ? 14 : 12] + (size_t)L * DFF * DM, WS_W + (size_t)hl * FFN_BYTES + GU_BYTES, DFF, DM, 0);
-        }
-    for (int j = 0; j < 2; ++j) { add(a.in[15] + (size_t)j * DM * AQKV, WS_WA + (size_t)j * A_BYTES, DM, AQKV, 0); add(a.in[16] + (size_t)j * 1024 * DM, WS_WA + (size_t)j * A_BYTES + AQ_BYTES, 1024, DM, 0); }
-    add(a.in[17], WS_WB, DM, BIN, 0); add(a.in[22], WS_WB + BI_BYTES, 4096, DM, 0);
-    add(a.in[23], WS_WC, DM, CIN, 0); add(a.in[30], WS_WC + CI_BYTES, 4096, DM, 0);
+    auto ffn = [&](int hl) { const int L = hl >> 1, wh = hl & 1;
+        add(a.in[wh ? 13 : 11] + (size_t)L * DM * NGU, WS_W + (size_t)hl * FFN_BYTES, DM, NGU, 1);
+        add(a.in[wh ? 14 : 12] + (size_t)L * DFF * DM, WS_W + (size_t)hl * FFN_BYTES + GU_BYTES, DFF, DM, 0); };
+    auto mixa = [&](int j) { add(a.in[15] + (size_t)j * DM * AQKV, WS_WA + (size_t)j * A_BYTES, DM, AQKV, 0); add(a.in[16] + (size_t)j * 1024 * DM, WS_WA + (size_t)j * A_BYTES + AQ_BYTES, 1024, DM, 0); };
+    a.slot[0][0] = items; ffn(0); mixa(0); a.slot[0][1] = items;
+    a.slot[1][0] = items; ffn(1); ffn(2); a.slot[1][1] = items;
+    a.slot[2][0] = items; add(a.in[17], WS_WB, DM, BIN, 0); a.slot[2][1] = items;
+    a.slot[3][0] = items; add(a.in[22], WS_WB + BI_BYTES, 4096, DM, 0); a.slot[3][1] = items;
+    a.slot[4][0] = items; ffn(3); ffn(4); add(a.in[23], WS_WC, DM, CIN, 0); add(a.in[30], WS_WC + CI_BYTES, 4096, DM, 0); ffn(5); ffn(6); mixa(1); ffn(7); a.slot[4][1] = items;
+    a.slot[5][0] = (int)(0.40 * CC_TOT); a.slot[5][1] = CC_TOT;
     a.nitems = items; a.pad = 0;
 }
 #if MK_MULTI
@@ -1406,7 +1477,7 @@
         } else if (layer == 1) {
             launch_phase<PH_BIN>(a, grid, stream, hl, zm, 0); launch_phase<PH_BPREP>(a, grid, stream, hl, zm, 0); launch_phase<PH_BCHAIN>(a, grid, stream, hl, zm, 0); launch_phase<PH_BOUT>(a, grid, stream, hl, zm, 0);
         } else {
-            launch_phase<PH_CIN>(a, grid, stream, hl, zm, 0); launch_phase<PH_CCHAIN>(a, grid, stream, hl, zm, 0); launch_phase<PH_CNORM>(a, grid, stream, hl, zm, 0); launch_phase<PH_COUT>(a, grid, stream, hl, zm, 0);
+            launch_phase<PH_CIN>(a, grid, stream, hl, zm, 0); launch_phase<PH_CPRE>(a, grid, stream, hl, zm, 0); launch_phase<PH_CCHAIN>(a, grid, stream, hl, zm, 0); launch_phase<PH_CNORM>(a, grid, stream, hl, zm, 0); launch_phase<PH_COUT>(a, grid, stream, hl, zm, 0);
         }
         launch_phase<PH_LN>(a, grid, stream, hl, zm, 0);
     }
@@ -1427,11 +1498,15 @@
     for (int u = F.tid; u < (LDS_BYTES - MISC_OFF) / 4; u += NWAVES * 64) ((LAS unsigned*)(F.lds + MISC_OFF))[u] = 0u;
     __syncthreads();
     XcdBarrier bar = xcd_barrier_post((unsigned*)(args.ws + WS_CTL) + CW_BAR, MISC + 8);
-#define RUN(PH, hl, zsi, j) do { asm volatile("; MARK_PHASE %0 %1" :: "i"(PH), "i"(zsi)); launder_frame(F); phase_body<PH>(F, args, hl, zsi, j); xcd_barrier(bar); } while (0)
+#ifndef DUP_PH
+#define DUP_PH -1
+#endif
+#define RUN1(PH, hl, zsi, j) do { asm volatile("; MARK_PHASE %0 %1" :: "i"(PH), "i"(zsi)); launder_frame(F); phase_body<PH>(F, args, hl, zsi, j); xcd_barrier(bar); } while (0)
+#define RUN(PH, hl, zsi, j) do { RUN1(PH, hl, zsi, j); if (PH == DUP_PH) RUN1(PH, hl, zsi, j); } while (0)
 #define FFN(hl, zsi) RUN(PH_GU, hl, zsi, 0); RUN(PH_DN, hl, zsi, 0); RUN(PH_LN, hl, zsi, 0)
 #define MIXA(zsi, j) RUN(PH_AQKV, 0, zsi, j); RUN(PH_ATT, 0, zsi, j); RUN(PH_AO, 0, zsi, j); RUN(PH_LN, 0, zsi, 0)
 #define MIXB(zsi) RUN(PH_BIN, 0, zsi, 0); RUN(PH_BPREP, 0, zsi, 0); RUN(PH_BCHAIN, 0, zsi, 0); RUN(PH_BOUT, 0, zsi, 0); RUN(PH_LN, 0, zsi, 0)
-#define MIXC(zsi) RUN(PH_CIN, 0, zsi, 0); RUN(PH_CCHAIN, 0, zsi, 0); RUN(PH_CNORM, 0, zsi, 0); RUN(PH_COUT, 0, zsi, 0); RUN(PH_LN, 0, zsi, 0)
+#define MIXC(zsi) RUN(PH_CIN, 0, zsi, 0); RUN(PH_CPRE, 0, zsi, 0); RUN(PH_CCHAIN, 0, zsi, 0); RUN(PH_CNORM, 0, zsi, 0); RUN(PH_COUT, 0, zsi, 0); RUN(PH_LN, 0, zsi, 0)
     RUN(PH_PRO, 0, 0, 0);
     FFN(0, 0); MIXA(1, 0); FFN(1, 2);
     FFN(2, 3); MIXB(4);    FFN(3, 5);
```

Measured after the change: 8.052 ms. 9.0% less time.
